# Performance work log

Hardware: AMD Instinct MI355X
Metric: run time of the kernel (lower is better)

Reference implementation:

```python
"""Hybrid autoregressive decoder trunk (YOCO-style dual path), 4 layers.

Layers 0..DEPTH//2-1 (self-decoder): S5 complex-diagonal state-space mixer + squared-ReLU MLP.
After the last S5 layer (including its MLP) one shared K/V (both differential branches) is
projected from the residual stream; layers DEPTH//2..DEPTH-1 (cross-decoder) run causal
differential attention against that single K/V with their own query projections.
A single T5 relative-position bias table (32 buckets x heads) is shared by all attention layers.
Every sub-layer uses sandwich RMSNorm (pre and post); the post-norm output is added to the residual.

Input  x: (BATCH, SEQ, D_MODEL) float32
Output  : (BATCH, SEQ, D_MODEL)
"""
import math
import jax, jax.numpy as jnp
from jax import lax

D_MODEL = 1024
BATCH = 4
SEQ = 8192
DEPTH = 4

N_SSM_LAYERS = DEPTH // 2
N_ATTN_LAYERS = DEPTH - N_SSM_LAYERS
SSM_GROUP = 16
SSM_GROUPS = D_MODEL // SSM_GROUP
SSM_STATE = 64
DT_MIN = 1e-3
DT_MAX = 1e-1
HEAD_DIM = 64
V_DIM = 2 * HEAD_DIM
N_HEADS = D_MODEL // (2 * HEAD_DIM)
QK_WIDTH = N_HEADS * 2 * HEAD_DIM
V_WIDTH = N_HEADS * V_DIM
D_FF = 4 * D_MODEL
NUM_BUCKETS = 32
MAX_DISTANCE = 128
Q_BLOCK = 128
NORM_EPS = 1e-6
NEG_INF = -1e30


def _rms_norm(x, gain):
    xf = x.astype(jnp.float32)
    y = xf * lax.rsqrt(jnp.mean(xf * xf, axis=-1, keepdims=True) + NORM_EPS)
    return (y * gain.astype(jnp.float32)).astype(x.dtype)


def _sq_relu_mlp(h, w_up, w_down):
    a = jax.nn.relu(h @ w_up)
    return (a * a) @ w_down


def _complex_linear_combine(left, right):
    a_re1, a_im1, b_re1, b_im1 = left
    a_re2, a_im2, b_re2, b_im2 = right
    a_re = a_re1 * a_re2 - a_im1 * a_im2
    a_im = a_re1 * a_im2 + a_im1 * a_re2
    b_re = a_re2 * b_re1 - a_im2 * b_im1 + b_re2
    b_im = a_re2 * b_im1 + a_im2 * b_re1 + b_im2
    return (a_re, a_im, b_re, b_im)


def _s5_mixer(h, w_in, a_re, a_im, log_dt, b_re, b_im, c_re, c_im, d_skip, w_glu):
    bsz, seqlen, _ = h.shape
    u = (h @ w_in).astype(jnp.float32).reshape(bsz, seqlen, SSM_GROUPS, SSM_GROUP)
    dt = jnp.exp(log_dt.astype(jnp.float32))[:, None]
    lr = a_re.astype(jnp.float32)
    li = a_im.astype(jnp.float32)
    mag = jnp.exp(lr * dt)
    ab_re = mag * jnp.cos(li * dt)
    ab_im = mag * jnp.sin(li * dt)
    den = lr * lr + li * li
    coef_re = ((ab_re - 1.0) * lr + ab_im * li) / den
    coef_im = (ab_im * lr - (ab_re - 1.0) * li) / den
    br = b_re.astype(jnp.float32)
    bi = b_im.astype(jnp.float32)
    bb_re = coef_re[..., None] * br - coef_im[..., None] * bi
    bb_im = coef_re[..., None] * bi + coef_im[..., None] * br
    bu_re = jnp.einsum('blgc,gpc->blgp', u, bb_re)
    bu_im = jnp.einsum('blgc,gpc->blgp', u, bb_im)
    a_seq_re = jnp.broadcast_to(ab_re, (1, seqlen, SSM_GROUPS, SSM_STATE))
    a_seq_im = jnp.broadcast_to(ab_im, (1, seqlen, SSM_GROUPS, SSM_STATE))
    _, _, s_re, s_im = lax.associative_scan(
        _complex_linear_combine, (a_seq_re, a_seq_im, bu_re, bu_im), axis=1)
    y = (jnp.einsum('blgp,gcp->blgc', s_re, c_re.astype(jnp.float32))
         - jnp.einsum('blgp,gcp->blgc', s_im, c_im.astype(jnp.float32)))
    y = y + d_skip.astype(jnp.float32).reshape(SSM_GROUPS, SSM_GROUP) * u
    y = jax.nn.gelu(y.reshape(bsz, seqlen, D_MODEL)).astype(h.dtype)
    val, gate = jnp.split(y @ w_glu, 2, axis=-1)
    return val * jax.nn.sigmoid(gate)


def _shared_kv(x, kv_norm, w_kv):
    bsz, seqlen, _ = x.shape
    kv = _rms_norm(x, kv_norm) @ w_kv
    k = kv[..., :QK_WIDTH].reshape(bsz, seqlen, N_HEADS, 2, HEAD_DIM)
    v = kv[..., QK_WIDTH:].reshape(bsz, seqlen, N_HEADS, V_DIM)
    k1 = jnp.transpose(k[..., 0, :], (0, 2, 1, 3))
    k2 = jnp.transpose(k[..., 1, :], (0, 2, 1, 3))
    v = jnp.transpose(v, (0, 2, 1, 3))
    return k1, k2, v


def _t5_bucket(rel):
    n = jnp.maximum(rel, 0)
    max_exact = NUM_BUCKETS // 2
    large = max_exact + (jnp.log(jnp.maximum(n, max_exact).astype(jnp.float32) / max_exact)
                         / math.log(MAX_DISTANCE / max_exact)
                         * (NUM_BUCKETS - max_exact)).astype(jnp.int32)
    large = jnp.minimum(large, NUM_BUCKETS - 1)
    return jnp.where(n < max_exact, n, large)


def _block_probs(q, k, bias, causal, scale):
    s = jnp.einsum('bhqd,bhkd->bhqk', q, k).astype(jnp.float32) * scale + bias
    return jax.nn.softmax(jnp.where(causal, s, NEG_INF), axis=-1)


def _diff_attention_mixer(h, k1, k2, v, w_q, lq1, lk1, lq2, lk2, head_norm, w_o,
                          rel_bias, lam_init):
    bsz, seqlen, _ = h.shape
    q = (h @ w_q).reshape(bsz, seqlen, N_HEADS, 2, HEAD_DIM)
    q1 = jnp.transpose(q[..., 0, :], (0, 2, 1, 3))
    q2 = jnp.transpose(q[..., 1, :], (0, 2, 1, 3))
    lam = (jnp.exp(jnp.sum(lq1.astype(jnp.float32) * lk1.astype(jnp.float32)))
           - jnp.exp(jnp.sum(lq2.astype(jnp.float32) * lk2.astype(jnp.float32)))
           + lam_init)
    scale = HEAD_DIM ** -0.5
    table = rel_bias.astype(jnp.float32)
    blocks = []
    for start in range(0, seqlen, Q_BLOCK):
        end = start + Q_BLOCK
        rel = jnp.arange(start, end)[:, None] - jnp.arange(end)[None, :]
        causal = rel >= 0
        bias = jnp.transpose(table[_t5_bucket(rel)], (2, 0, 1))
        p1 = _block_probs(q1[:, :, start:end], k1[:, :, :end], bias, causal, scale)
        p2 = _block_probs(q2[:, :, start:end], k2[:, :, :end], bias, causal, scale)
        w = p1 - lam * p2
        blocks.append(jnp.einsum('bhqk,bhkv->bhqv', w, v[:, :, :end].astype(jnp.float32)))
    o = jnp.concatenate(blocks, axis=2)
    o = o * lax.rsqrt(jnp.mean(o * o, axis=-1, keepdims=True) + NORM_EPS)
    o = o * head_norm.astype(jnp.float32) * (1.0 - lam_init)
    o = jnp.transpose(o, (0, 2, 1, 3)).reshape(bsz, seqlen, V_WIDTH).astype(h.dtype)
    return o @ w_o


def setup_inputs(seed: int = 0) -> dict:
    key = jax.random.key(seed)
    ks = jax.random.split(key, 32)
    f32 = jnp.float32

    def nrm(k, shape, scale):
        return jax.random.normal(k, shape, f32) * scale

    def gain(k, shape):
        return 1.0 + nrm(k, shape, 0.05)

    na, nb = N_SSM_LAYERS, N_ATTN_LAYERS
    x = nrm(ks[0], (BATCH, SEQ, D_MODEL), 1.0)
    norm_mixer_pre = gain(ks[1], (DEPTH, D_MODEL))
    norm_mixer_post = gain(ks[2], (DEPTH, D_MODEL))
    norm_mlp_pre = gain(ks[3], (DEPTH, D_MODEL))
    norm_mlp_post = gain(ks[4], (DEPTH, D_MODEL))
    mlp_w_up = nrm(ks[5], (DEPTH, D_MODEL, D_FF), D_MODEL ** -0.5)
    mlp_w_down = nrm(ks[6], (DEPTH, D_FF, D_MODEL), D_FF ** -0.5)
    ssm_w_in = nrm(ks[7], (na, D_MODEL, D_MODEL), D_MODEL ** -0.5)
    ssm_a_re = -0.5 + nrm(ks[8], (na, SSM_GROUPS, SSM_STATE), 0.01)
    ssm_a_im = (math.pi * jnp.arange(SSM_STATE, dtype=f32))[None, None, :] \
        + nrm(ks[9], (na, SSM_GROUPS, SSM_STATE), 0.01)
    ssm_log_dt = jax.random.uniform(ks[10], (na, SSM_GROUPS), f32,
                                    minval=math.log(DT_MIN), maxval=math.log(DT_MAX))
    ssm_b_re = nrm(ks[11], (na, SSM_GROUPS, SSM_STATE, SSM_GROUP), SSM_GROUP ** -0.5)
    ssm_b_im = nrm(ks[12], (na, SSM_GROUPS, SSM_STATE, SSM_GROUP), SSM_GROUP ** -0.5)
    ssm_c_re = nrm(ks[13], (na, SSM_GROUPS, SSM_GROUP, SSM_STATE), SSM_STATE ** -0.5)
    ssm_c_im = nrm(ks[14], (na, SSM_GROUPS, SSM_GROUP, SSM_STATE), SSM_STATE ** -0.5)
    ssm_d = nrm(ks[15], (na, D_MODEL), 1.0)
    ssm_w_glu = nrm(ks[16], (na, D_MODEL, 2 * D_MODEL), D_MODEL ** -0.5)
    kv_norm = gain(ks[17], (D_MODEL,))
    w_kv = nrm(ks[18], (D_MODEL, QK_WIDTH + V_WIDTH), D_MODEL ** -0.5)
    attn_w_q = nrm(ks[19], (nb, D_MODEL, QK_WIDTH), D_MODEL ** -0.5)
    attn_lambda_q1 = nrm(ks[20], (nb, HEAD_DIM), 0.1)
    attn_lambda_k1 = nrm(ks[21], (nb, HEAD_DIM), 0.1)
    attn_lambda_q2 = nrm(ks[22], (nb, HEAD_DIM), 0.1)
    attn_lambda_k2 = nrm(ks[23], (nb, HEAD_DIM), 0.1)
    attn_head_norm = gain(ks[24], (nb, V_DIM))
    attn_w_o = nrm(ks[25], (nb, V_WIDTH, D_MODEL), V_WIDTH ** -0.5)
    rel_bias = nrm(ks[26], (NUM_BUCKETS, N_HEADS), 0.3)
    return {"x": x,
            "norm_mixer_pre": norm_mixer_pre, "norm_mixer_post": norm_mixer_post,
            "norm_mlp_pre": norm_mlp_pre, "norm_mlp_post": norm_mlp_post,
            "mlp_w_up": mlp_w_up, "mlp_w_down": mlp_w_down,
            "ssm_w_in": ssm_w_in, "ssm_a_re": ssm_a_re, "ssm_a_im": ssm_a_im,
            "ssm_log_dt": ssm_log_dt, "ssm_b_re": ssm_b_re, "ssm_b_im": ssm_b_im,
            "ssm_c_re": ssm_c_re, "ssm_c_im": ssm_c_im, "ssm_d": ssm_d,
            "ssm_w_glu": ssm_w_glu,
            "kv_norm": kv_norm, "w_kv": w_kv,
            "attn_w_q": attn_w_q, "attn_lambda_q1": attn_lambda_q1,
            "attn_lambda_k1": attn_lambda_k1, "attn_lambda_q2": attn_lambda_q2,
            "attn_lambda_k2": attn_lambda_k2, "attn_head_norm": attn_head_norm,
            "attn_w_o": attn_w_o, "rel_bias": rel_bias}


def reference(x, norm_mixer_pre, norm_mixer_post, norm_mlp_pre, norm_mlp_post,
              mlp_w_up, mlp_w_down,
              ssm_w_in, ssm_a_re, ssm_a_im, ssm_log_dt, ssm_b_re, ssm_b_im,
              ssm_c_re, ssm_c_im, ssm_d, ssm_w_glu,
              kv_norm, w_kv,
              attn_w_q, attn_lambda_q1, attn_lambda_k1, attn_lambda_q2, attn_lambda_k2,
              attn_head_norm, attn_w_o, rel_bias):
    k1 = k2 = v = None
    for layer in range(DEPTH):
        h = _rms_norm(x, norm_mixer_pre[layer])
        if layer < N_SSM_LAYERS:
            i = layer
            mix = _s5_mixer(h, ssm_w_in[i], ssm_a_re[i], ssm_a_im[i], ssm_log_dt[i],
                            ssm_b_re[i], ssm_b_im[i], ssm_c_re[i], ssm_c_im[i],
                            ssm_d[i], ssm_w_glu[i])
        else:
            if layer == N_SSM_LAYERS:
                k1, k2, v = _shared_kv(x, kv_norm, w_kv)
            j = layer - N_SSM_LAYERS
            lam_init = 0.8 - 0.6 * math.exp(-0.3 * layer)
            mix = _diff_attention_mixer(h, k1, k2, v, attn_w_q[j],
                                        attn_lambda_q1[j], attn_lambda_k1[j],
                                        attn_lambda_q2[j], attn_lambda_k2[j],
                                        attn_head_norm[j], attn_w_o[j], rel_bias, lam_init)
        x = x + _rms_norm(mix, norm_mixer_post[layer])
        h = _rms_norm(x, norm_mlp_pre[layer])
        x = x + _rms_norm(_sq_relu_mlp(h, mlp_w_up[layer], mlp_w_down[layer]),
                          norm_mlp_post[layer])
    return x
```

## Files before the change

kernel.hip:

```cpp
#include <hip/hip_runtime.h>
#include <hip/hip_cooperative_groups.h>
#include <cstdio>
#include <cstdint>
namespace cg = cooperative_groups;

#define LAS __attribute__((address_space(3)))
typedef unsigned short bf16_t;
typedef short bf16x8 __attribute__((ext_vector_type(8)));
typedef float f32x4 __attribute__((ext_vector_type(4)));
typedef float f32x16 __attribute__((ext_vector_type(16)));
typedef unsigned u32x4 __attribute__((ext_vector_type(4)));
typedef unsigned u32x2 __attribute__((ext_vector_type(2)));

constexpr int TOK = 32768, DM = 1024, FF = 4096, SEQ = 8192;
constexpr int NG = 64, GS = 16, NP = 64;
constexpr int CL = 32;
constexpr int NCH = TOK / CL;
constexpr int UGP = CL * GS + 2 * NP;
constexpr float EPS = 1e-6f;
constexpr float LOG2E = 1.4426950408889634f;

constexpr size_t MiB = 1u << 20;
constexpr size_t WS_BIAS = 0;
constexpr size_t WS_SCAL = 4096;
constexpr size_t WS_LAML = 8192;
constexpr size_t WS_BAR = 131072;
constexpr size_t WS_UP23 = 1 * MiB;
constexpr size_t WS_DN23 = 17 * MiB;
constexpr size_t WS_KVW = 33 * MiB;
constexpr size_t WS_QW = 37 * MiB;
constexpr size_t WS_OW = 41 * MiB;
constexpr size_t WS_UP01 = 45 * MiB;
constexpr size_t WS_DN01 = 61 * MiB;
constexpr size_t WS_WIN = 77 * MiB;
constexpr size_t WS_GLU = 81 * MiB;
constexpr size_t WS_TM = 89 * MiB;
constexpr size_t WS_SIN = 169 * MiB;
constexpr size_t WS_K = 45 * MiB;
constexpr size_t WS_VT = 109 * MiB;
constexpr size_t WS_HM = 186 * MiB;
constexpr size_t WS_ACT = 250 * MiB;
constexpr size_t WS_UG = WS_ACT;
constexpr size_t WS_Z = WS_ACT + 80 * MiB;
constexpr size_t WS_YG = WS_ACT + 112 * MiB;
constexpr size_t WS_Q = WS_ACT;
constexpr size_t WS_ON = WS_ACT + 64 * MiB;
constexpr size_t WS_HKV = WS_ACT + 128 * MiB;
constexpr size_t WS_OB = WS_ACT + 128 * MiB;
constexpr size_t WS_END = 506 * MiB;

constexpr int LDS_BYTES = 147456;
#ifndef REPEAT_MASK
#define REPEAT_MASK 0
#endif

__device__ __forceinline__ unsigned cvt_pk_bf16(float lo, float hi) { unsigned r; asm("v_cvt_pk_bf16_f32 %0, %1, %2" : "=v"(r) : "v"(lo), "v"(hi)); return r; }
__device__ __forceinline__ float bf_lo(unsigned w) { return __uint_as_float(w << 16); }
__device__ __forceinline__ float bf_hi(unsigned w) { return __uint_as_float(w & 0xffff0000u); }
__device__ __forceinline__ float fexp2(float x) { return __builtin_amdgcn_exp2f(x); }
__device__ __forceinline__ float frcp(float x) { return __builtin_amdgcn_rcpf(x); }
__device__ __forceinline__ float max3f(float a, float b, float c) { float r; asm("v_max3_f32 %0, %1, %2, %3" : "=v"(r) : "v"(a), "v"(b), "v"(c)); return r; }
__device__ __forceinline__ float max2f(float a, float b) { float r; asm("v_max_f32_e32 %0, %1, %2" : "=v"(r) : "v"(a), "v"(b)); return r; }
__device__ __forceinline__ int opaque_tid() { int t_ = threadIdx.x; asm volatile("" : "+v"(t_)); return t_; }
__device__ __forceinline__ float wave_sum(float v) {
#pragma unroll
    for (int o = 32; o >= 1; o >>= 1) v += __shfl_xor(v, o);
    return v;
}
__device__ __forceinline__ float gelu_tanh(float y) {
    const float t = y * (1.5957691216057308f + 0.07135481627f * y * y);
    return y * frcp(1.0f + fexp2(-t * LOG2E));
}

namespace pg8 {
constexpr int BM = 256, BK = 64, HALF = 128, HTB = HALF * BK * 2, STAGE_BYTES = 8 * HTB;
__host__ __device__ __forceinline__ int lds_byte(int r, int c) { const int st = (r >> 4) * 2 + (c >> 5), rr = r & 15, cc = c & 31, ob = rr * 64 + cc * 2; return st * 1024 + (ob ^ (((ob >> 9) & 1) << 5)); }
__host__ __device__ __forceinline__ void stage_rc(int b, int& R, int& C) { const int st = b / 1024, sb = b % 1024, swz = sb ^ (((sb >> 9) & 1) << 5); R = (st >> 1) * 16 + swz / 64; C = (st & 1) * 32 + (swz % 64) / 2; }
__host__ __device__ __forceinline__ int perm32(int rho) { const int n = rho >> 4, i = rho & 15; return 8 * (i >> 2) + 4 * n + (i & 3); }

struct Unit { int pm, pn, arow, brow; };
enum { ORD_STATIC = 0, ORD_Z = 1, ORD_Y = 2 };
enum { EPI_STORE = 0, EPI_RELU2 = 1, EPI_GLU = 2, EPI_UG = 3, EPI_Z = 4, EPI_Y = 5, EPI_VT = 6 };
struct Job { const bf16_t* A; const bf16_t* Bt; int lda, ldb, K, ord, M, N, epi, ldc; float scale; void* O; const void* x1; const void* x2; };

__device__ __forceinline__ bool next_unit(const Job& jb, int G, int bx, int vc, int i, Unit& u) {
    if (jb.ord == ORD_STATIC) {
        const int nM = jb.M / BM, nN = jb.N / BM, nwg = nM * nN;
        const long L = (long)i * G + bx; if (L >= nwg) return false;
        int wgid = (int)L; { const int q = nwg / 8, r = nwg % 8, xcd = wgid % 8, off = wgid / 8; wgid = (xcd < r ? xcd * (q + 1) : r * (q + 1) + (xcd - r) * q) + off; }
        const int nig = 8 * nN, gid = wgid / nig, fm = gid * 8, gsz = (nM - fm) < 8 ? (nM - fm) : 8;
        u.pm = fm + ((wgid % nig) % gsz); u.pn = (wgid % nig) / gsz; u.arow = u.pm * BM; u.brow = u.pn * BM; return true;
    } else if (jb.ord == ORD_Z) {
        const int L = i * G + vc; if (L >= NG * 4) return false; u.pm = L; u.pn = 0; u.arow = L * BM; u.brow = (L >> 2) * 128; return true;
    } else {
        const int L = i * G + vc; if (L >= NG * 8) return false; const int g = L >> 3, r = L & 7; u.pm = g * 4 + (r >> 1); u.pn = g * 2 + (r & 1); u.arow = u.pm * BM; u.brow = u.pn * BM; return true;
    }
}

typedef f32x4 Acc[2][2][4][2];
__device__ __forceinline__ u32x4 pack8(const f32x4 v0, const f32x4 v1) { u32x4 w; w.x = cvt_pk_bf16(v0[0], v0[1]); w.y = cvt_pk_bf16(v0[2], v0[3]); w.z = cvt_pk_bf16(v1[0], v1[1]); w.w = cvt_pk_bf16(v1[2], v1[3]); return w; }

__device__ __forceinline__ void epilogue(const Job& jb, const Acc& acc, const Unit& u) {
    int t_ = threadIdx.x; asm volatile("" : "+v"(t_));
    const int wid_ = __builtin_amdgcn_readfirstlane(t_ >> 6), wr = wid_ >> 2, wc = wid_ & 3, fr = t_ & 15, fq = (t_ & 63) >> 4;
    const int row0 = u.pm * BM + wr * 64 + fr;
#ifdef EPI_MASK
    const int epi_ = ((1 << jb.epi) & EPI_MASK) ? jb.epi : 0;
#else
    const int epi_ = jb.epi;
#endif
    if (epi_ == EPI_STORE || epi_ == EPI_RELU2) {
        bf16_t* O = (bf16_t*)jb.O; const int col0 = u.pn * BM + wc * 32 + 8 * fq; const bool r2 = epi_ == EPI_RELU2; const float scale = jb.scale;
#pragma unroll
        for (int ai = 0; ai < 2; ++ai)
#pragma unroll
            for (int m = 0; m < 4; ++m) { bf16_t* rowp = O + (size_t)(row0 + ai * HALF + m * 16) * jb.ldc + col0;
#pragma unroll
                for (int bj = 0; bj < 2; ++bj) { f32x4 v0 = acc[ai][bj][m][0], v1 = acc[ai][bj][m][1];
                    if (r2) {
#pragma unroll
                        for (int e = 0; e < 4; ++e) { const float a = fmaxf(v0[e], 0.f), b = fmaxf(v1[e], 0.f); v0[e] = a * a; v1[e] = b * b; } }
                    v0 = v0 * scale; v1 = v1 * scale;
                    *(u32x4*)(rowp + bj * HALF) = pack8(v0, v1); } }
    } else if (epi_ == EPI_GLU) {
        bf16_t* O = (bf16_t*)jb.O; const int col0 = u.pn * HALF + wc * 32 + 8 * fq;
#pragma unroll
        for (int ai = 0; ai < 2; ++ai)
#pragma unroll
            for (int m = 0; m < 4; ++m) { bf16_t* rowp = O + (size_t)(row0 + ai * HALF + m * 16) * DM + col0;
                f32x4 o0, o1;
#pragma unroll
                for (int e = 0; e < 4; ++e) { o0[e] = acc[ai][0][m][0][e] * frcp(1.0f + fexp2(-acc[ai][1][m][0][e] * LOG2E)); o1[e] = acc[ai][0][m][1][e] * frcp(1.0f + fexp2(-acc[ai][1][m][1][e] * LOG2E)); }
                *(u32x4*)rowp = pack8(o0, o1); }
    } else if (epi_ == EPI_UG) {
        bf16_t* Ug = (bf16_t*)jb.O;
#pragma unroll
        for (int ai = 0; ai < 2; ++ai)
#pragma unroll
            for (int m = 0; m < 4; ++m) { const int tok = row0 + ai * HALF + m * 16;
#pragma unroll
                for (int bj = 0; bj < 2; ++bj) { const int g = u.pn * 16 + bj * 8 + wc * 2 + (fq >> 1);
                    *(u32x4*)(Ug + ((size_t)(g * NCH + (tok >> 5)) * UGP + (tok & 31) * 16 + (fq & 1) * 8)) = pack8(acc[ai][bj][m][0], acc[ai][bj][m][1]); } }
    } else if (epi_ == EPI_Z) {
        float* Z = (float*)jb.O; const int col0 = wc * 32 + 8 * fq;
#pragma unroll
        for (int ai = 0; ai < 2; ++ai)
#pragma unroll
            for (int m = 0; m < 4; ++m) { float* p = Z + (size_t)(row0 + ai * HALF + m * 16) * 128 + col0;
                *(f32x4*)p = acc[ai][0][m][0]; *(f32x4*)(p + 4) = acc[ai][0][m][1]; }
    } else if (epi_ == EPI_VT) {
        bf16_t* O = (bf16_t*)jb.O; const int col0 = u.pn * BM + wc * 32 + 8 * fq;
#pragma unroll
        for (int ai = 0; ai < 2; ++ai)
#pragma unroll
            for (int m = 0; m < 4; ++m) { const int row = row0 + ai * HALF + m * 16;
#pragma unroll
                for (int bj = 0; bj < 2; ++bj) { const int col = col0 + bj * HALF;
                    const size_t off = ((size_t)(((col >> 13) * 8 + (row >> 7)) * 128 + ((col & 8191) >> 6)) << 13) + (row & 127) * 64 + (col & 63);
                    *(u32x4*)(O + off) = pack8(acc[ai][bj][m][0], acc[ai][bj][m][1]); } }
    } else {
        const bf16_t* Ug = (const bf16_t*)jb.x1; const float* dsk = (const float*)jb.x2; bf16_t* YG = (bf16_t*)jb.O;
        const int g = u.pm >> 2, n0 = (u.pm & 3) * BM + wr * 64 + fr, c0 = (u.pn & 1) * BM + wc * 32 + 8 * fq;
        const int co0 = (fq & 1) * 8;
        const f32x4 d0 = *(const f32x4*)(dsk + g * 16 + co0), d1 = *(const f32x4*)(dsk + g * 16 + co0 + 4);
#pragma unroll
        for (int ai = 0; ai < 2; ++ai)
#pragma unroll
            for (int m = 0; m < 4; ++m) { const int n = n0 + ai * HALF + m * 16;
#pragma unroll
                for (int bj = 0; bj < 2; ++bj) { const int cc = c0 + bj * HALF, j = cc >> 4;
                    const u32x4 uu = *(const u32x4*)(Ug + ((size_t)(g * NCH + n) * UGP + cc));
                    const f32x4 v0 = acc[ai][bj][m][0], v1 = acc[ai][bj][m][1];
                    f32x4 y0, y1;
                    y0[0] = v0[0] + d0[0] * bf_lo(uu.x); y0[1] = v0[1] + d0[1] * bf_hi(uu.x); y0[2] = v0[2] + d0[2] * bf_lo(uu.y); y0[3] = v0[3] + d0[3] * bf_hi(uu.y);
                    y1[0] = v1[0] + d1[0] * bf_lo(uu.z); y1[1] = v1[1] + d1[1] * bf_hi(uu.z); y1[2] = v1[2] + d1[2] * bf_lo(uu.w); y1[3] = v1[3] + d1[3] * bf_hi(uu.w);
#pragma unroll
                    for (int e = 0; e < 4; ++e) { y0[e] = gelu_tanh(y0[e]); y1[e] = gelu_tanh(y1[e]); }
                    *(u32x4*)(YG + ((size_t)(n * CL + j) * DM + g * 16 + co0)) = pack8(y0, y1); } }
    }
}

__device__ __forceinline__ void gemm_phase(LAS unsigned char* lds, const Job& g, const int G, const int bx, const int vc, const int tid_unused) {
    const int tid = opaque_tid(); (void)tid_unused;
    const int wid = __builtin_amdgcn_readfirstlane(tid >> 6), lane = tid & 63, wr = wid >> 2, wc = wid & 3, fr = lane & 15, fq = lane >> 4;
    const int K = g.K, nt = K / BK;
    unsigned voffA[2], voffB[2];
#pragma unroll
    for (int i = 0; i < 2; ++i) { int R, C; stage_rc(tid * 16 + i * 8192, R, C); const int Rb = (R & ~31) + perm32(R & 31);
        voffA[i] = (unsigned)(R * g.lda + C) * 2u; voffB[i] = (unsigned)(Rb * g.ldb + C) * 2u; }
    const size_t kstep = (size_t)(BK * 2);
    const size_t hstepA = (size_t)HALF * g.lda * 2, hstepB = (size_t)HALF * g.ldb * 2;
    const size_t rowA = (size_t)g.lda * 2, rowB = (size_t)g.ldb * 2;
    const unsigned ldsw = (unsigned)wid * 1024u;
    const int aoff = lds_byte(wr * 64 + fr, fq * 8), boff = lds_byte(wc * 32 + fr, fq * 8);
#define PG8_SA(b, h) (((b) * 2 + (h)) * HTB)
#define PG8_SB(b, h) ((4 + (b) * 2 + (h)) * HTB)
#define PG8_STAGE(bufoff, gbase, voff) do { _Pragma("unroll") for (int _i = 0; _i < 2; ++_i) \
        __builtin_amdgcn_global_load_lds((const unsigned*)((const char*)(gbase) + (voff)[_i]), (LAS unsigned*)(lds + (bufoff) + ldsw + _i * 8192), 16, 0, 0); } while (0)
#define PG8_LDA(dst, b, h) do { _Pragma("unroll") for (int m = 0; m < 4; ++m) _Pragma("unroll") for (int k = 0; k < 2; ++k) dst[m][k] = *(const LAS bf16x8*)(lds + PG8_SA(b, h) + aoff + m * 2048 + k * 1024); } while (0)
#define PG8_LDB(dst, b, h) do { _Pragma("unroll") for (int n = 0; n < 2; ++n) _Pragma("unroll") for (int k = 0; k < 2; ++k) dst[n][k] = *(const LAS bf16x8*)(lds + PG8_SB(b, h) + boff + n * 2048 + k * 1024); } while (0)
#define PG8_MMA(ai, bj, At, Bt) do { __builtin_amdgcn_s_setprio(1); _Pragma("unroll") for (int m = 0; m < 4; ++m) _Pragma("unroll") for (int n = 0; n < 2; ++n) _Pragma("unroll") for (int k = 0; k < 2; ++k) \
        acc[ai][bj][m][n] = __builtin_amdgcn_mfma_f32_16x16x32_bf16(Bt[n][k], At[m][k], acc[ai][bj][m][n], 0, 0, 0); __builtin_amdgcn_s_setprio(0); } while (0)
#define PG8_WAIT_V(n) asm volatile("s_waitcnt vmcnt(" #n ")" ::: "memory")
#define PG8_WAIT_L(n) asm volatile("s_waitcnt lgkmcnt(" #n ")" ::: "memory")
#define PG8_BAR __builtin_amdgcn_s_barrier()
#define PG8_SCHED __builtin_amdgcn_sched_barrier(0)
    Unit cur, nxt; int ui = 0;
    if (!next_unit(g, G, bx, vc, 0, cur)) return;
    Acc acc;
#pragma unroll
    for (int a = 0; a < 2; ++a)
#pragma unroll
        for (int b = 0; b < 2; ++b)
#pragma unroll
            for (int m = 0; m < 4; ++m)
#pragma unroll
                for (int n = 0; n < 2; ++n) acc[a][b][m][n] = (f32x4){0.f, 0.f, 0.f, 0.f};
    bf16x8 At[4][2], B0[2][2], B1[2][2];
    const char* cA = (const char*)g.A + (size_t)cur.arow * rowA; const char* cB = (const char*)g.Bt + (size_t)cur.brow * rowB;
    PG8_STAGE(PG8_SB(0, 0), cB, voffB); PG8_STAGE(PG8_SB(0, 1), cB + hstepB, voffB); PG8_STAGE(PG8_SA(0, 0), cA, voffA); PG8_STAGE(PG8_SA(0, 1), cA + hstepA, voffA);
    if (wr == 1) PG8_BAR;
    PG8_WAIT_V(2); PG8_BAR;
    PG8_STAGE(PG8_SB(1, 0), cB + kstep, voffB); PG8_STAGE(PG8_SA(1, 0), cA + kstep, voffA); PG8_STAGE(PG8_SB(1, 1), cB + hstepB + kstep, voffB);
    PG8_WAIT_V(6); PG8_BAR;
    for (;;) {
        const bool has_next = next_unit(g, G, bx, vc, ui + 1, nxt);
        const char* nA = has_next ? (const char*)g.A + (size_t)nxt.arow * rowA : cA; const char* nB = has_next ? (const char*)g.Bt + (size_t)nxt.brow * rowB : cB;
        for (int t = 0; t < nt; t += 2) {
            const bool last = (t == nt - 2);
            const char* a1 = cA + (size_t)(t + 1) * kstep;
            const char* a2 = last ? nA : cA + (size_t)(t + 2) * kstep; const char* b2 = last ? nB : cB + (size_t)(t + 2) * kstep;
            const char* a3 = a2 + kstep; const char* b3 = b2 + kstep;
            PG8_LDB(B0, 0, 0); PG8_LDB(B1, 0, 1); PG8_SCHED; PG8_LDA(At, 0, 0); PG8_STAGE(PG8_SA(1, 1), a1 + hstepA, voffA);
            PG8_WAIT_V(8); PG8_WAIT_L(0); PG8_BAR; PG8_MMA(0, 0, At, B0); PG8_MMA(0, 1, At, B1); PG8_BAR; PG8_SCHED;
            PG8_LDA(At, 0, 1); PG8_STAGE(PG8_SB(0, 0), b2, voffB); PG8_STAGE(PG8_SB(0, 1), b2 + hstepB, voffB); PG8_STAGE(PG8_SA(0, 0), a2, voffA);
            PG8_WAIT_V(8); PG8_WAIT_L(0); PG8_BAR; PG8_MMA(1, 0, At, B0); PG8_MMA(1, 1, At, B1); PG8_BAR; PG8_SCHED;
            PG8_LDB(B0, 1, 0); PG8_LDB(B1, 1, 1); PG8_SCHED; PG8_LDA(At, 1, 0); PG8_STAGE(PG8_SA(0, 1), a2 + hstepA, voffA);
            PG8_WAIT_V(8); PG8_WAIT_L(0); PG8_BAR; PG8_MMA(0, 0, At, B0); PG8_MMA(0, 1, At, B1); PG8_BAR; PG8_SCHED;
            PG8_LDA(At, 1, 1); PG8_STAGE(PG8_SB(1, 0), b3, voffB); PG8_STAGE(PG8_SB(1, 1), b3 + hstepB, voffB); PG8_STAGE(PG8_SA(1, 0), a3, voffA);
            PG8_WAIT_V(8); PG8_WAIT_L(0); PG8_BAR; PG8_MMA(1, 0, At, B0); PG8_MMA(1, 1, At, B1); PG8_BAR; PG8_SCHED;
        }
        if (wr == 0) PG8_BAR;
        epilogue(g, acc, cur);
        if (!has_next) break;
#pragma unroll
        for (int a = 0; a < 2; ++a)
#pragma unroll
            for (int b = 0; b < 2; ++b)
#pragma unroll
                for (int m = 0; m < 4; ++m)
#pragma unroll
                    for (int n = 0; n < 2; ++n) acc[a][b][m][n] = (f32x4){0.f, 0.f, 0.f, 0.f};
        cur = nxt; cA = nA; cB = nB; ++ui;
        if (wr == 1) PG8_BAR;
    }
    PG8_WAIT_V(0);
    PG8_BAR;
#undef PG8_SA
#undef PG8_SB
#undef PG8_STAGE
#undef PG8_LDA
#undef PG8_LDB
#undef PG8_MMA
#undef PG8_WAIT_V
#undef PG8_WAIT_L
#undef PG8_BAR
#undef PG8_SCHED
}
}

#define XB_TMO      128
#define XB_XCNT(j)  (256  + 64 * (j))
#define XB_XSUB(j)  (1280 + 64 * (j))
#define XB_XGEN(j)  (2304 + 64 * (j))
#define XB_TOP      3328
#define XB_TOPGEN   3392
#define XCD_BAR_WORDS 3456
#define XB_SPIN_CAP (1u << 22)
__device__ __forceinline__ unsigned xb_ld(unsigned* p)              { return __hip_atomic_load(p, __ATOMIC_RELAXED, __HIP_MEMORY_SCOPE_AGENT); }
__device__ __forceinline__ unsigned xb_add(unsigned* p, unsigned v) { return __hip_atomic_fetch_add(p, v, __ATOMIC_RELAXED, __HIP_MEMORY_SCOPE_AGENT); }
__device__ __forceinline__ unsigned xb_xcc_id() { return (unsigned)__builtin_amdgcn_s_getreg((3 << 11) | 20) & 0xFu; }
#define XB_SPIN(cond, bar) do { unsigned _sp = 0; while (cond) { __builtin_amdgcn_s_sleep(1); \
    if ((++_sp & 255u) == 0u) { if (xb_ld(&(bar)[XB_TMO])) break; if (_sp > XB_SPIN_CAP) { atomicAdd(&(bar)[XB_TMO], 1u); break; } } } } while (0)
struct XcdBarrier { unsigned* bar; unsigned x; volatile LAS unsigned* st; };
__device__ __forceinline__ XcdBarrier xcd_barrier_post(unsigned* bar, volatile LAS unsigned* st) {
    XcdBarrier b; b.bar = bar; b.x = xb_xcc_id(); b.st = st;
    if (threadIdx.x == 0) (void)xb_add(&bar[XB_XCNT(b.x)], 1u);
    return b;
}
__device__ __forceinline__ void xcd_barrier_complete(unsigned* bar, unsigned x, unsigned& nloc, unsigned& nx) {
    const unsigned G = gridDim.x * gridDim.y * gridDim.z;
    unsigned sum, cnt, mine, sp = 0u;
    for (;;) {
        sum = 0u; cnt = 0u; mine = 0u;
#pragma unroll
        for (unsigned j = 0; j < 16; ++j) { const unsigned c = xb_ld(&bar[XB_XCNT(j)]); sum += c; cnt += (c > 0u) ? 1u : 0u; mine = (j == x) ? c : mine; }
        if (sum == G) break;
        __builtin_amdgcn_s_sleep(1);
        if ((++sp & 255u) == 0u) { if (xb_ld(&bar[XB_TMO])) break; if (sp > XB_SPIN_CAP) { atomicAdd(&bar[XB_TMO], 1u); break; } }
    }
    nloc = mine > 0u ? mine : 1u; nx = cnt > 0u ? cnt : 1u;
}
__device__ __forceinline__ void xcd_barrier(const XcdBarrier& b) {
    asm volatile("s_waitcnt vmcnt(0)" ::: "memory");
    __syncthreads();
    if (threadIdx.x == 0) {
        unsigned* bar = b.bar;
        __builtin_amdgcn_s_waitcnt(0);
        unsigned nloc = b.st[0], nx = b.st[1];
        if (nloc == 0u) { xcd_barrier_complete(bar, b.x, nloc, nx); b.st[0] = nloc; b.st[1] = nx; }
        const unsigned old = xb_add(&bar[XB_XSUB(b.x)], 1u);
        const unsigned gen = old / nloc;
        if (old + 1u == (gen + 1u) * nloc) {
            __builtin_amdgcn_fence(__ATOMIC_RELEASE, "agent");
            asm volatile("s_waitcnt vmcnt(0)" ::: "memory");
            const unsigned og = xb_add(&bar[XB_TOP], 1u);
            const unsigned tg = og / nx;
            if (og + 1u == (tg + 1u) * nx) xb_add(&bar[XB_TOPGEN], 1u);
            else XB_SPIN(xb_ld(&bar[XB_TOPGEN]) == tg, bar);
            __builtin_amdgcn_fence(__ATOMIC_ACQUIRE, "agent");
            xb_add(&bar[XB_XGEN(b.x)], 1u);
            asm volatile("s_waitcnt vmcnt(0)" ::: "memory");
        } else {
            XB_SPIN(xb_ld(&bar[XB_XGEN(b.x)]) == gen, bar);
            __builtin_amdgcn_fence(__ATOMIC_ACQUIRE, "agent");
            asm volatile("s_waitcnt vmcnt(0)" ::: "memory");
        }
    }
    __syncthreads();
}

struct Params {
    const float* in[27];
    float* out;
    unsigned char* ws;
};

struct Ctx { LAS unsigned char* lds; int tid, lane, wid, G, bx, vc; };

__device__ __forceinline__ bool wdesc(int i, const Params& p, const float*& src, bf16_t*& dst, int& K, int& N, int& glu) {
    unsigned char* ws = p.ws; glu = 0;
    if (i < 4) { src = p.in[5] + (size_t)i * DM * FF; dst = (bf16_t*)(ws + (i < 2 ? WS_UP01 : WS_UP23)) + (size_t)(i & 1) * DM * FF; K = DM; N = FF; return true; }
    if (i < 8) { const int l = i - 4; src = p.in[6] + (size_t)l * DM * FF; dst = (bf16_t*)(ws + (l < 2 ? WS_DN01 : WS_DN23)) + (size_t)(l & 1) * DM * FF; K = FF; N = DM; return true; }
    if (i < 10) { const int l = i - 8; src = p.in[7] + (size_t)l * DM * DM; dst = (bf16_t*)(ws + WS_WIN) + (size_t)l * DM * DM; K = DM; N = DM; return true; }
    if (i < 12) { const int l = i - 10; src = p.in[16] + (size_t)l * DM * 2 * DM; dst = (bf16_t*)(ws + WS_GLU) + (size_t)l * DM * 2 * DM; K = DM; N = 2 * DM; glu = 1; return true; }
    if (i < 13) { src = p.in[18]; dst = (bf16_t*)(ws + WS_KVW); K = DM; N = 2 * DM; return true; }
    if (i < 15) { const int l = i - 13; src = p.in[19] + (size_t)l * DM * DM; dst = (bf16_t*)(ws + WS_QW) + (size_t)l * DM * DM; K = DM; N = DM; return true; }
    if (i < 17) { const int l = i - 15; src = p.in[25] + (size_t)l * DM * DM; dst = (bf16_t*)(ws + WS_OW) + (size_t)l * DM * DM; K = DM; N = DM; return true; }
    return false;
}
__device__ __forceinline__ bool wlocate(int f, const Params& p, const float*& src, bf16_t*& dst, int& K, int& N, int& n0, int& k0, int& sc0) {
    int base = 0;
    for (int i = 0; ; ++i) {
        int glu;
        if (!wdesc(i, p, src, dst, K, N, glu)) return false;
        const int ntk = K >> 6, nt = ntk * (N >> 6);
        if (f < base + nt) { const int t = f - base; n0 = (t / ntk) << 6; k0 = (t % ntk) << 6;
            sc0 = glu ? (((n0 >> 7) & 1) * DM + (n0 >> 8) * 128 + (n0 & 127)) : n0; return true; }
        base += nt;
    }
}
constexpr int NCONV_TILES = 11264;
__device__ void convert_weights(const Ctx& c, const Params& p) {
    LAS float* T = (LAS float*)c.lds;
    int f, fstep, fend;
    if (c.G == 256) { if (c.bx < 128) { f = c.bx; fstep = 128; fend = 128 * 38; } else { f = 128 * 38 + (c.bx - 128); fstep = 128; fend = NCONV_TILES; } }
    else { f = c.bx; fstep = c.G; fend = NCONV_TILES; }
    const float* src; bf16_t* dst; int K, N, n0, k0, sc0;
    bool have = (f < fend) && wlocate(f, p, src, dst, K, N, n0, k0, sc0);
    f32x4 v0, v1;
    const int ctid = opaque_tid(); const int kk = ctid >> 4, c4 = (ctid & 15) * 4;
    if (have) { v0 = *(const f32x4*)(src + (size_t)(k0 + kk) * N + sc0 + c4); v1 = *(const f32x4*)(src + (size_t)(k0 + 32 + kk) * N + sc0 + c4); }
    int par = 0;
    while (have) {
        const f32x4 a0 = v0, a1 = v1; bf16_t* cdst = dst; const int cK = K, cn0 = n0, ck0 = k0;
        f += fstep;
        have = (f < fend) && wlocate(f, p, src, dst, K, N, n0, k0, sc0);
        if (have) { v0 = *(const f32x4*)(src + (size_t)(k0 + kk) * N + sc0 + c4); v1 = *(const f32x4*)(src + (size_t)(k0 + 32 + kk) * N + sc0 + c4); }
        LAS float* Tb = T + par * (64 * 65);
        Tb[(c4 + 0) * 65 + kk] = a0[0]; Tb[(c4 + 1) * 65 + kk] = a0[1]; Tb[(c4 + 2) * 65 + kk] = a0[2]; Tb[(c4 + 3) * 65 + kk] = a0[3];
        Tb[(c4 + 0) * 65 + 32 + kk] = a1[0]; Tb[(c4 + 1) * 65 + 32 + kk] = a1[1]; Tb[(c4 + 2) * 65 + 32 + kk] = a1[2]; Tb[(c4 + 3) * 65 + 32 + kk] = a1[3];
        __syncthreads();
        { const int nn = ctid >> 3, k8 = (ctid & 7) * 8; const LAS float* r = Tb + nn * 65 + k8;
          u32x4 w; w.x = cvt_pk_bf16(r[0], r[1]); w.y = cvt_pk_bf16(r[2], r[3]); w.z = cvt_pk_bf16(r[4], r[5]); w.w = cvt_pk_bf16(r[6], r[7]);
          *(u32x4*)(cdst + (size_t)(cn0 + nn) * cK + ck0 + k8) = w; }
        par ^= 1;
    }
    __syncthreads();
}

__device__ void ssm_tables(const Ctx& c, const Params& p, int layer, int g) {
    LAS float* lamp = (LAS float*)c.lds;
    LAS float* bbar = lamp + 33 * 64 * 2;
    LAS float* ccp = bbar + 64 * 16 * 2;
    LAS float* Kt = ccp + 16 * 64 * 2;
    LAS float* coef = Kt + 32 * 256;
    const int tid = opaque_tid();
    const size_t lg = (size_t)layer * NG + g;
    if (tid < 64) {
        const int pp = tid;
        const float dt = expf(p.in[10][lg]);
        const float lr = p.in[8][lg * NP + pp], li = p.in[9][lg * NP + pp];
        const float mag = expf(lr * dt), ar = mag * cosf(li * dt), ai = mag * sinf(li * dt);
        const float den = lr * lr + li * li;
        coef[pp * 2] = ((ar - 1.0f) * lr + ai * li) / den; coef[pp * 2 + 1] = (ai * lr - (ar - 1.0f) * li) / den;
        float pr = 1.0f, pi = 0.0f; asm volatile("" : "+v"(pr), "+v"(pi));
        for (int k = 0; k <= 32; ++k) { lamp[(k * 64 + pp) * 2] = pr; lamp[(k * 64 + pp) * 2 + 1] = pi; const float nr = pr * ar - pi * ai, ni = pr * ai + pi * ar; pr = nr; pi = ni; }
        float* lamL = (float*)(p.ws + WS_LAML) + (lg * NP + pp) * 2;
        lamL[0] = lamp[(32 * 64 + pp) * 2]; lamL[1] = lamp[(32 * 64 + pp) * 2 + 1];
    }
    __syncthreads();
    for (int e = tid; e < 1024; e += 512) {
        const int pp = e >> 4, cc = e & 15;
        const float br = p.in[11][lg * 1024 + e], bi = p.in[12][lg * 1024 + e], cr = coef[pp * 2], ci = coef[pp * 2 + 1];
        bbar[e * 2] = cr * br - ci * bi; bbar[e * 2 + 1] = cr * bi + ci * br;
        ccp[e * 2] = p.in[13][lg * 1024 + e]; ccp[e * 2 + 1] = p.in[14][lg * 1024 + e];
        (void)cc;
    }
    __syncthreads();
    {
        const int k = tid >> 4, co = tid & 15;
        float acc16[16];
#pragma unroll
        for (int q = 0; q < 16; ++q) acc16[q] = 0.f;
        for (int pp = 0; pp < 64; ++pp) {
            const float lr = lamp[(k * 64 + pp) * 2], li = lamp[(k * 64 + pp) * 2 + 1], cr = ccp[(co * 64 + pp) * 2], ci = ccp[(co * 64 + pp) * 2 + 1];
            const float wr = cr * lr - ci * li, wi = cr * li + ci * lr;
            const LAS f32x4* bb = (const LAS f32x4*)(bbar + pp * 32);
#pragma unroll
            for (int q = 0; q < 8; ++q) { const f32x4 b = bb[q]; acc16[2 * q] += wr * b[0] - wi * b[1]; acc16[2 * q + 1] += wr * b[2] - wi * b[3]; }
        }
#pragma unroll
        for (int q = 0; q < 16; ++q) Kt[(k * 16 + co) * 16 + q] = acc16[q];
    }
    __syncthreads();
    bf16_t* Tm = (bf16_t*)(p.ws + WS_TM) + (size_t)layer * NG * 512 * UGP + (size_t)g * 512 * UGP;
    for (int e = tid; e < 512 * 80; e += 512) {
        const int row = e / 80, ch = e % 80, j = row >> 4, co = row & 15;
        float v[8];
        if (ch < 64) { const int i = ch >> 1, ci0 = (ch & 1) * 8;
#pragma unroll
            for (int q = 0; q < 8; ++q) v[q] = (i <= j) ? Kt[((j - i) * 16 + co) * 16 + ci0 + q] : 0.f;
        } else { const int p0 = (ch - 64) * 8;
#pragma unroll
            for (int q = 0; q < 8; ++q) { const int pq = p0 + q, pp = pq & 63;
                const float lr = lamp[((j + 1) * 64 + pp) * 2], li = lamp[((j + 1) * 64 + pp) * 2 + 1], cr = ccp[(co * 64 + pp) * 2], ci = ccp[(co * 64 + pp) * 2 + 1];
                v[q] = pq < 64 ? (cr * lr - ci * li) : -(cr * li + ci * lr); }
        }
        u32x4 w; w.x = cvt_pk_bf16(v[0], v[1]); w.y = cvt_pk_bf16(v[2], v[3]); w.z = cvt_pk_bf16(v[4], v[5]); w.w = cvt_pk_bf16(v[6], v[7]);
        *(u32x4*)(Tm + (size_t)row * UGP + ch * 8) = w;
    }
    bf16_t* Sin = (bf16_t*)(p.ws + WS_SIN) + (size_t)layer * NG * 128 * 512 + (size_t)g * 128 * 512;
    for (int e = tid; e < 128 * 64; e += 512) {
        const int row = e >> 6, ch = e & 63, pp = row & 63, i = ch >> 1, ci0 = (ch & 1) * 8;
        const float lr = lamp[((31 - i) * 64 + pp) * 2], li = lamp[((31 - i) * 64 + pp) * 2 + 1];
        float v[8];
#pragma unroll
        for (int q = 0; q < 8; ++q) { const float br = bbar[(pp * 16 + ci0 + q) * 2], bi = bbar[(pp * 16 + ci0 + q) * 2 + 1]; v[q] = row < 64 ? (lr * br - li * bi) : (lr * bi + li * br); }
        u32x4 w; w.x = cvt_pk_bf16(v[0], v[1]); w.y = cvt_pk_bf16(v[2], v[3]); w.z = cvt_pk_bf16(v[4], v[5]); w.w = cvt_pk_bf16(v[6], v[7]);
        *(u32x4*)(Sin + (size_t)row * 512 + ch * 8) = w;
    }
    __syncthreads();
}

__device__ void small_tables(const Ctx& c, const Params& p) {
    float* bt = (float*)(p.ws + WS_BIAS);
    const int stid = opaque_tid();
    for (int e = stid; e < 8 * 128; e += 512) {
        const int h = e >> 7, n = e & 127;
        int bk = n;
        if (n >= 16) { const int th[16] = {16, 19, 21, 24, 27, 31, 35, 40, 46, 52, 59, 67, 77, 87, 99, 113}; bk = 15;
#pragma unroll
            for (int q = 0; q < 16; ++q) bk += (n >= th[q]) ? 1 : 0; }
        bt[e] = (p.in[26][bk * 8 + h] - p.in[26][31 * 8 + h]) * LOG2E;
    }
    if (stid < 2) {
        const int j = stid; float s1 = 0.f, s2 = 0.f;
        for (int q = 0; q < 64; ++q) { s1 += p.in[20][j * 64 + q] * p.in[21][j * 64 + q]; s2 += p.in[22][j * 64 + q] * p.in[23][j * 64 + q]; }
        const float li = 0.8f - 0.6f * expf(-0.3f * (float)(j + 2));
        float* sc = (float*)(p.ws + WS_SCAL) + j * 4;
        sc[0] = expf(s1) - expf(s2) + li; sc[1] = 1.0f - li; sc[2] = 0.f; sc[3] = 0.f;
    }
}

__device__ void norm_phase(const Ctx& c, const float* xin, float* xout, const bf16_t* mix, const float* gpost, const float* gpre, bf16_t* hout, const float* gkv, bf16_t* hkv) {
    const int tid_ = opaque_tid(), lane = tid_ & 63, wid_ = __builtin_amdgcn_readfirstlane(tid_ >> 6);
    for (int r0 = (wid_ * c.G + c.bx) * 4; r0 < TOK; r0 += 8 * c.G * 4) {
        f32x4 xv[4][4]; u32x4 mw[4][2];
#pragma unroll
        for (int rr = 0; rr < 4; ++rr)
#pragma unroll
            for (int k = 0; k < 2; ++k) { const float* xp = xin + (size_t)(r0 + rr) * DM + k * 512 + lane * 8; xv[rr][2 * k] = *(const f32x4*)xp; xv[rr][2 * k + 1] = *(const f32x4*)(xp + 4); }
        if (mix) {
#pragma unroll
            for (int rr = 0; rr < 4; ++rr)
#pragma unroll
                for (int k = 0; k < 2; ++k) mw[rr][k] = *(const u32x4*)(mix + (size_t)(r0 + rr) * DM + k * 512 + lane * 8);
        }
#pragma unroll
        for (int rr = 0; rr < 4; ++rr) {
            const int row = r0 + rr;
            float x[16];
#pragma unroll
            for (int q = 0; q < 4; ++q)
#pragma unroll
                for (int e = 0; e < 4; ++e) x[q * 4 + e] = xv[rr][q][e];
            if (mix) {
                float mv[16]; float ss = 0.f;
#pragma unroll
                for (int k = 0; k < 2; ++k) { const u32x4 w = mw[rr][k];
                    mv[k * 8 + 0] = bf_lo(w.x); mv[k * 8 + 1] = bf_hi(w.x); mv[k * 8 + 2] = bf_lo(w.y); mv[k * 8 + 3] = bf_hi(w.y); mv[k * 8 + 4] = bf_lo(w.z); mv[k * 8 + 5] = bf_hi(w.z); mv[k * 8 + 6] = bf_lo(w.w); mv[k * 8 + 7] = bf_hi(w.w); }
#pragma unroll
                for (int e = 0; e < 16; ++e) ss += mv[e] * mv[e];
                ss = wave_sum(ss);
                const float rs = rsqrtf(ss * (1.0f / DM) + EPS);
#pragma unroll
                for (int k = 0; k < 2; ++k) { const float* gp = gpost + k * 512 + lane * 8; const f32x4 ga = *(const f32x4*)gp, gb = *(const f32x4*)(gp + 4);
#pragma unroll
                    for (int e = 0; e < 4; ++e) { x[k * 8 + e] += mv[k * 8 + e] * rs * ga[e]; x[k * 8 + 4 + e] += mv[k * 8 + 4 + e] * rs * gb[e]; }
                    float* xo = xout + (size_t)row * DM + k * 512 + lane * 8;
                    *(f32x4*)xo = (f32x4){x[k * 8 + 0], x[k * 8 + 1], x[k * 8 + 2], x[k * 8 + 3]}; *(f32x4*)(xo + 4) = (f32x4){x[k * 8 + 4], x[k * 8 + 5], x[k * 8 + 6], x[k * 8 + 7]}; }
            }
            if (gpre) {
                float ss = 0.f;
#pragma unroll
                for (int e = 0; e < 16; ++e) ss += x[e] * x[e];
                ss = wave_sum(ss);
                const float rs = rsqrtf(ss * (1.0f / DM) + EPS);
#pragma unroll
                for (int k = 0; k < 2; ++k) { const float* gp = gpre + k * 512 + lane * 8; const f32x4 ga = *(const f32x4*)gp, gb = *(const f32x4*)(gp + 4);
                    u32x4 w; w.x = cvt_pk_bf16(x[k * 8 + 0] * rs * ga[0], x[k * 8 + 1] * rs * ga[1]); w.y = cvt_pk_bf16(x[k * 8 + 2] * rs * ga[2], x[k * 8 + 3] * rs * ga[3]);
                    w.z = cvt_pk_bf16(x[k * 8 + 4] * rs * gb[0], x[k * 8 + 5] * rs * gb[1]); w.w = cvt_pk_bf16(x[k * 8 + 6] * rs * gb[2], x[k * 8 + 7] * rs * gb[3]);
                    *(u32x4*)(hout + (size_t)row * DM + k * 512 + lane * 8) = w;
                    if (gkv) { const float* kp = gkv + k * 512 + lane * 8; const f32x4 ka = *(const f32x4*)kp, kb = *(const f32x4*)(kp + 4);
                        u32x4 w2; w2.x = cvt_pk_bf16(x[k * 8 + 0] * rs * ka[0], x[k * 8 + 1] * rs * ka[1]); w2.y = cvt_pk_bf16(x[k * 8 + 2] * rs * ka[2], x[k * 8 + 3] * rs * ka[3]);
                        w2.z = cvt_pk_bf16(x[k * 8 + 4] * rs * kb[0], x[k * 8 + 5] * rs * kb[1]); w2.w = cvt_pk_bf16(x[k * 8 + 6] * rs * kb[2], x[k * 8 + 7] * rs * kb[3]);
                        *(u32x4*)(hkv + (size_t)row * DM + k * 512 + lane * 8) = w2; } }
            }
        }
    }
}

__device__ void scan_phase(const Ctx& c, const Params& p, int layer) {
    const float* Z = (const float*)(p.ws + WS_Z); bf16_t* Ug = (bf16_t*)(p.ws + WS_UG);
    const float* lamL = (const float*)(p.ws + WS_LAML) + (size_t)layer * NG * NP * 2;
    const int tid_ = opaque_tid(), wid_ = __builtin_amdgcn_readfirstlane(tid_ >> 6);
    for (int pr = wid_ * c.G + c.bx; pr < 4 * NG; pr += 8 * c.G) {
        const int b = pr >> 6, g = pr & 63, pp = tid_ & 63;
        const float lr = lamL[(g * NP + pp) * 2], li = lamL[(g * NP + pp) * 2 + 1];
        float sr = 0.f, si = 0.f;
        const size_t row0 = (size_t)g * NCH + b * 256;
#pragma unroll 8
        for (int ch = 0; ch < 256; ++ch) {
            const float zr = Z[(row0 + ch) * 128 + pp], zi = Z[(row0 + ch) * 128 + 64 + pp];
            bf16_t* o = Ug + (row0 + ch) * UGP + 512 + pp;
            const unsigned w = cvt_pk_bf16(sr, si);
            o[0] = (bf16_t)(w & 0xffffu); o[64] = (bf16_t)(w >> 16);
            const float nr = lr * sr - li * si + zr, ni = lr * si + li * sr + zi; sr = nr; si = ni;
        }
    }
}

__device__ void scan_after_z(const Ctx& c, const Params& p, int layer) {
    asm volatile("s_waitcnt vmcnt(0)" ::: "memory"); __syncthreads();
    __builtin_amdgcn_fence(__ATOMIC_ACQUIRE, "agent");
    asm volatile("s_waitcnt vmcnt(0)" ::: "memory");
    const float* Z = (const float*)(p.ws + WS_Z); bf16_t* Ug = (bf16_t*)(p.ws + WS_UG);
    const float* lamL = (const float*)(p.ws + WS_LAML) + (size_t)layer * NG * NP * 2;
    const int tid_ = opaque_tid(), wid_ = __builtin_amdgcn_readfirstlane(tid_ >> 6), pp = tid_ & 63;
    for (int i = wid_; ; i += 8) {
        const int L = i * c.G + c.vc; if (L >= 4 * NG) break;
        const int g = L >> 2, b = L & 3;
        const float lr = lamL[(g * NP + pp) * 2], li = lamL[(g * NP + pp) * 2 + 1];
        float sr = 0.f, si = 0.f;
        const size_t row0 = (size_t)g * NCH + b * 256;
#pragma unroll 8
        for (int ch = 0; ch < 256; ++ch) {
            const float zr = Z[(row0 + ch) * 128 + pp], zi = Z[(row0 + ch) * 128 + 64 + pp];
            bf16_t* o = Ug + (row0 + ch) * UGP + 512 + pp;
            const unsigned w = cvt_pk_bf16(sr, si);
            o[0] = (bf16_t)(w & 0xffffu); o[64] = (bf16_t)(w >> 16);
            const float nr = lr * sr - li * si + zr, ni = lr * si + li * sr + zi; sr = nr; si = ni;
        }
    }
}

#define ATTN_DMA(gp, ldsoff) __builtin_amdgcn_global_load_lds((const unsigned*)(gp), (LAS unsigned*)(lds + (ldsoff)), 16, 0, 0)
#define ATTN_PV(PB, VBASE) do { \
    bf16x8 fa__[8], fb__[8]; \
    _Pragma("unroll") for (int q_ = 0; q_ < 8; ++q_) fa__[q_] = *(LAS const bf16x8*)((VBASE) + (q_ >> 2) * 4096 + vo[q_ & 3]); \
    __builtin_amdgcn_sched_barrier(0); \
    _Pragma("unroll") for (int q_ = 0; q_ < 8; ++q_) fb__[q_] = *(LAS const bf16x8*)((VBASE) + (2 + (q_ >> 2)) * 4096 + vo[q_ & 3]); \
    _Pragma("unroll") for (int q_ = 0; q_ < 8; ++q_) o[q_ & 1] = __builtin_amdgcn_mfma_f32_32x32x16_bf16(fa__[(q_ & 1) * 4 + (q_ >> 1)], PB[q_ >> 1], o[q_ & 1], 0, 0, 0); \
    __builtin_amdgcn_sched_barrier(0); \
    _Pragma("unroll") for (int q_ = 0; q_ < 8; ++q_) o[2 + (q_ & 1)] = __builtin_amdgcn_mfma_f32_32x32x16_bf16(fb__[(q_ & 1) * 4 + (q_ >> 1)], PB[q_ >> 1], o[2 + (q_ & 1)], 0, 0, 0); \
    __builtin_amdgcn_sched_barrier(0); } while (0)
#define ATTN_QK(P0, P1, KB) do { \
    bf16x8 kf_[4]; \
    _Pragma("unroll") for (int d0 = 0; d0 < 4; ++d0) kf_[d0] = *(LAS const bf16x8*)((KB) + ko[d0]); \
    __builtin_amdgcn_sched_barrier(0); \
    P0 = __builtin_amdgcn_mfma_f32_32x32x16_bf16(kf_[0], qf[0], negm, 0, 0, 0); \
    _Pragma("unroll") for (int d0 = 1; d0 < 4; ++d0) P0 = __builtin_amdgcn_mfma_f32_32x32x16_bf16(kf_[d0], qf[d0], P0, 0, 0, 0); \
    __builtin_amdgcn_sched_barrier(0); \
    _Pragma("unroll") for (int d0 = 0; d0 < 4; ++d0) kf_[d0] = *(LAS const bf16x8*)((KB) + 4096 + ko[d0]); \
    __builtin_amdgcn_sched_barrier(0); \
    P1 = __builtin_amdgcn_mfma_f32_32x32x16_bf16(kf_[0], qf[0], negm, 0, 0, 0); \
    _Pragma("unroll") for (int d0 = 1; d0 < 4; ++d0) P1 = __builtin_amdgcn_mfma_f32_32x32x16_bf16(kf_[d0], qf[d0], P1, 0, 0, 0); \
    __builtin_amdgcn_sched_barrier(0); } while (0)
#define ATTN_BAND(P0, P1, DD) do { \
    __builtin_amdgcn_sched_barrier(0); \
    _Pragma("unroll") for (int r = 0; r < 16; ++r) { const int d0_ = (DD) - (16 * (r >> 3) + (r & 7)); P0[r] += btab[1 + min(max(d0_, -1), 127)]; } \
    __builtin_amdgcn_sched_barrier(0); \
    _Pragma("unroll") for (int r = 0; r < 16; ++r) { const int d1_ = (DD) - 32 - (16 * (r >> 3) + (r & 7)); P1[r] += btab[1 + min(max(d1_, -1), 127)]; } \
    __builtin_amdgcn_sched_barrier(0); } while (0)
#define ATTN_EXP(P0, P1, PB) do { \
    float ls0_ = 0.f, ls1_ = 0.f; \
    _Pragma("unroll") for (int r = 0; r < 16; ++r) { P0[r] = fexp2(P0[r]); P1[r] = fexp2(P1[r]); ls0_ += P0[r]; ls1_ += P1[r]; } \
    lrun += ls0_ + ls1_; \
    _Pragma("unroll") for (int q = 0; q < 2; ++q) { u32x4 w0_, w1_; \
        w0_.x = cvt_pk_bf16(P0[q * 8 + 0], P0[q * 8 + 1]); w0_.y = cvt_pk_bf16(P0[q * 8 + 2], P0[q * 8 + 3]); w0_.z = cvt_pk_bf16(P0[q * 8 + 4], P0[q * 8 + 5]); w0_.w = cvt_pk_bf16(P0[q * 8 + 6], P0[q * 8 + 7]); \
        w1_.x = cvt_pk_bf16(P1[q * 8 + 0], P1[q * 8 + 1]); w1_.y = cvt_pk_bf16(P1[q * 8 + 2], P1[q * 8 + 3]); w1_.z = cvt_pk_bf16(P1[q * 8 + 4], P1[q * 8 + 5]); w1_.w = cvt_pk_bf16(P1[q * 8 + 6], P1[q * 8 + 7]); \
        PB[q] = __builtin_bit_cast(bf16x8, w0_); PB[2 + q] = __builtin_bit_cast(bf16x8, w1_); } } while (0)
__device__ void attn_phase(const Ctx& c, const bf16_t* Q, const bf16_t* Kg, const bf16_t* Vt, bf16_t* OB, const float* biasT) {
    constexpr int KSUB = 8192, VSUB = 16384, STAGE = 49152, VS_OFF = 16384, BT_OFF = 98304;
    LAS unsigned char* lds = c.lds;
    LAS unsigned char* ldsr = lds; asm volatile("" : "+s"(ldsr) :: "memory");
    for (int itu = 0; ; ++itu) {
        const int L = itu * c.G + c.vc; if (L >= 2048) break;
        const int tid = opaque_tid(), lane = tid & 63, wid = __builtin_amdgcn_readfirstlane(tid >> 6), l31 = lane & 31, hi = lane >> 5;
        const int i7 = 7 - (L >> 8), trip = (L & 255) >> 2, j4 = L & 3;
        const int qb = (i7 & 1) ? (8 * (i7 >> 1) + 7 - j4) : (8 * (i7 >> 1) + j4);
        const int b = trip >> 4, h = (trip >> 1) & 7, br = trip & 1, q0 = qb * 256, NI = 2 * qb + 2;
        const int prow = (l31 & ~12) | ((l31 & 4) << 1) | ((l31 & 8) >> 1);
        const int kbase = prow * 128, krx = (prow >> 1) & 7;
        const int vbase = VS_OFF + l31 * 128, vx0 = hi ^ ((l31 >> 1) & 7);
        int ko[4], vo[4];
#pragma unroll
        for (int q = 0; q < 4; ++q) { ko[q] = (((q << 1) | hi) ^ krx) << 4; vo[q] = (vx0 ^ (q << 1)) << 4; }
        const int kr0 = 8 * wid + (lane >> 3), kc = (lane & 7) ^ ((kr0 >> 1) & 7);
        const int vr0 = 8 * wid + (lane >> 3), vcx = (lane & 7) ^ ((vr0 >> 1) & 7);
        const int dst0 = wid * 1024, dst1 = (wid + 8) * 1024;
        LAS const float* btab = (LAS const float*)(lds + BT_OFF);
        const size_t tokb = (size_t)b * SEQ;
        const bf16_t* kg = Kg + (tokb + kr0) * DM + h * 128 + br * 64 + kc * 8;
        const bf16_t* vg = Vt + ((size_t)((b * 8 + h) * 128) << 13) + vr0 * 64 + vcx * 8;
        const bf16_t* qp = Q + (tokb + q0 + wid * 32 + l31) * DM + h * 128 + br * 64 + hi * 8;
        bf16x8 qf[4];
#pragma unroll
        for (int d0 = 0; d0 < 4; ++d0) qf[d0] = *(const bf16x8*)(qp + d0 * 16);
        if (tid < 128) ((LAS float*)(lds + BT_OFF))[1 + tid] = biasT[h * 128 + tid];
        if (tid == 128) ((LAS float*)(lds + BT_OFF))[0] = -1e30f;
#pragma unroll
        for (int sb = 0; sb < 2; ++sb) {
            ATTN_DMA(kg + (size_t)sb * 64 * DM, sb * KSUB + dst0);
            ATTN_DMA(vg + (size_t)sb * 8192, VS_OFF + sb * VSUB + dst0); ATTN_DMA(vg + (size_t)sb * 8192 + 4096, VS_OFF + sb * VSUB + dst1);
        }
        f32x16 o[4], negm;
#pragma unroll
        for (int r = 0; r < 16; ++r) { o[0][r] = 0.f; o[1][r] = 0.f; o[2][r] = 0.f; o[3][r] = 0.f; negm[r] = 0.f; }
        float lrun = 0.f;
        const int qrow = q0 + wid * 32 + l31;
        for (int it = 0; it < NI; ++it) {
            const int st = it & 1, kt0 = it * 128;
            asm volatile("s_waitcnt vmcnt(0) lgkmcnt(0)\n\ts_barrier" ::: "memory");
            if (it + 1 < NI) { const int s2 = (st ^ 1) * STAGE;
#pragma unroll
                for (int sb = 0; sb < 2; ++sb) { const bf16_t* kn = kg + (size_t)(kt0 + 128 + sb * 64) * DM; const bf16_t* vn = vg + (size_t)((it + 1) * 2 + sb) * 8192;
                    ATTN_DMA(kn, s2 + sb * KSUB + dst0);
                    ATTN_DMA(vn, s2 + VS_OFF + sb * VSUB + dst0); ATTN_DMA(vn + 4096, s2 + VS_OFF + sb * VSUB + dst1); } }
            LAS const unsigned char* kbp = ldsr + st * STAGE + kbase;
            LAS const unsigned char* vbp = ldsr + st * STAGE + vbase;
#pragma unroll
            for (int sb = 0; sb < 2; ++sb) {
                f32x16 pa0, pa1;
                ATTN_QK(pa0, pa1, kbp + sb * KSUB);
                if (it >= NI - 3) { const int dd = qrow - kt0 - sb * 64 - 8 * hi; ATTN_BAND(pa0, pa1, dd); }
                float mxa = max3f(pa0[0], pa0[1], pa1[0]), mxb = max3f(pa0[2], pa0[3], pa1[1]); mxa = max3f(mxa, pa1[2], pa1[3]);
#pragma unroll
                for (int r = 4; r < 16; r += 4) { mxa = max3f(mxa, pa0[r], pa0[r + 1]); mxb = max3f(mxb, pa0[r + 2], pa0[r + 3]); mxa = max3f(mxa, pa1[r], pa1[r + 1]); mxb = max3f(mxb, pa1[r + 2], pa1[r + 3]); }
                float mx = max2f(mxa, mxb);
                { const auto rr_ = __builtin_amdgcn_permlane32_swap(__float_as_uint(mx), __float_as_uint(mx), false, false); mx = max2f(__uint_as_float(rr_[0]), __uint_as_float(rr_[1])); }
                if ((it == 0 && sb == 0) || __any(mx > 8.0f)) {
                    const float delta = (it == 0 && sb == 0) ? mx : fmaxf(mx, 0.f), alpha = fexp2(-delta); lrun *= alpha;
#pragma unroll
                    for (int r = 0; r < 16; ++r) { pa0[r] -= delta; pa1[r] -= delta; negm[r] -= delta; }
#pragma unroll
                    for (int q = 0; q < 4; ++q) o[q] = o[q] * alpha;
                }
                bf16x8 pk[4];
                ATTN_EXP(pa0, pa1, pk);
                ATTN_PV(pk, vbp + sb * VSUB);
            }
        }
        {
            const int te = opaque_tid(), le31 = te & 31, hie = (te & 63) >> 5, wide = __builtin_amdgcn_readfirstlane(te >> 6);
            const float inv = frcp(lrun + __shfl_xor(lrun, 32));
            bf16_t* op = OB + (size_t)br * TOK * DM + ((size_t)b * SEQ + q0 + wide * 32 + le31) * DM + h * 128;
#pragma unroll
            for (int blk = 0; blk < 4; ++blk)
#pragma unroll
                for (int r4 = 0; r4 < 4; ++r4) { const int dv = blk * 32 + 8 * r4 + 4 * hie;
                    u32x2 w; w.x = cvt_pk_bf16(o[blk][r4 * 4 + 0] * inv, o[blk][r4 * 4 + 1] * inv); w.y = cvt_pk_bf16(o[blk][r4 * 4 + 2] * inv, o[blk][r4 * 4 + 3] * inv);
                    *(u32x2*)(op + dv) = w; }
        }
        __syncthreads();
    }
}
#undef ATTN_PV
#undef ATTN_QK
#undef ATTN_BAND
#undef ATTN_EXP
#undef ATTN_DMA

__device__ void attn_combine(const Ctx& c, const bf16_t* OB, bf16_t* ON, const float* scal, const float* hn) {
    const int tid_ = opaque_tid(), lane = tid_ & 63, wid_ = __builtin_amdgcn_readfirstlane(tid_ >> 6);
    const float lam = scal[0], onem = scal[1];
    for (int r0 = (wid_ * c.G + c.bx) * 4; r0 < TOK; r0 += 8 * c.G * 4) {
        u32x4 a[4][2], bb[4][2];
#pragma unroll
        for (int rr = 0; rr < 4; ++rr)
#pragma unroll
            for (int k = 0; k < 2; ++k) { const size_t off = (size_t)(r0 + rr) * DM + k * 512 + lane * 8; a[rr][k] = *(const u32x4*)(OB + off); bb[rr][k] = *(const u32x4*)(OB + (size_t)TOK * DM + off); }
#pragma unroll
        for (int rr = 0; rr < 4; ++rr)
#pragma unroll
            for (int k = 0; k < 2; ++k) {
                const u32x4 x1 = a[rr][k], x2 = bb[rr][k];
                float v[8];
                v[0] = bf_lo(x1.x) - lam * bf_lo(x2.x); v[1] = bf_hi(x1.x) - lam * bf_hi(x2.x); v[2] = bf_lo(x1.y) - lam * bf_lo(x2.y); v[3] = bf_hi(x1.y) - lam * bf_hi(x2.y);
                v[4] = bf_lo(x1.z) - lam * bf_lo(x2.z); v[5] = bf_hi(x1.z) - lam * bf_hi(x2.z); v[6] = bf_lo(x1.w) - lam * bf_lo(x2.w); v[7] = bf_hi(x1.w) - lam * bf_hi(x2.w);
                float ss = 0.f;
#pragma unroll
                for (int e = 0; e < 8; ++e) ss += v[e] * v[e];
                ss += __shfl_xor(ss, 1); ss += __shfl_xor(ss, 2); ss += __shfl_xor(ss, 4); ss += __shfl_xor(ss, 8);
                const float rs = rsqrtf(ss * (1.0f / 128.0f) + EPS) * onem;
                const int dv = (lane & 15) * 8; const f32x4 g0 = *(const f32x4*)(hn + dv), g1 = *(const f32x4*)(hn + dv + 4);
                u32x4 w; w.x = cvt_pk_bf16(v[0] * rs * g0[0], v[1] * rs * g0[1]); w.y = cvt_pk_bf16(v[2] * rs * g0[2], v[3] * rs * g0[3]);
                w.z = cvt_pk_bf16(v[4] * rs * g1[0], v[5] * rs * g1[1]); w.w = cvt_pk_bf16(v[6] * rs * g1[2], v[7] * rs * g1[3]);
                *(u32x4*)(ON + (size_t)(r0 + rr) * DM + k * 512 + lane * 8) = w;
            }
    }
}

__global__ void __launch_bounds__(512, 2) yoco_fwd(Params p) {
    extern __shared__ __attribute__((aligned(16))) unsigned char lds_raw[];
    cg::grid_group grid = cg::this_grid();
    Ctx c; c.lds = (LAS unsigned char*)lds_raw; c.tid = threadIdx.x; c.lane = c.tid & 63; c.wid = __builtin_amdgcn_readfirstlane(c.tid >> 6);
    c.G = gridDim.x; c.bx = blockIdx.x; c.vc = (c.G % 8 == 0) ? (c.bx % 8) * (c.G / 8) + c.bx / 8 : c.bx;
    unsigned char* ws = p.ws;
    float* X = p.out;
    { volatile LAS unsigned* xst0 = (volatile LAS unsigned*)(c.lds + 131072); if (c.tid < 4) xst0[c.tid] = 0u; }
    __syncthreads();
    (void)xcd_barrier_post((unsigned*)(ws + WS_BAR), (volatile LAS unsigned*)(c.lds + 131072));
    bf16_t* HM = (bf16_t*)(ws + WS_HM); bf16_t* ACT = (bf16_t*)(ws + WS_ACT);
    bf16_t* UG = (bf16_t*)(ws + WS_UG); float* Zb = (float*)(ws + WS_Z); bf16_t* YG = (bf16_t*)(ws + WS_YG);
    bf16_t* Qb = (bf16_t*)(ws + WS_Q); bf16_t* ONb = (bf16_t*)(ws + WS_ON); bf16_t* HKV = (bf16_t*)(ws + WS_HKV);
    bf16_t* Kb = (bf16_t*)(ws + WS_K); bf16_t* Vtb = (bf16_t*)(ws + WS_VT);

    enum { K_PRO = 0, K_WIN = 1, K_Z = 2, K_SCAN = 3, K_Y = 4, K_GLU = 5, K_NORMA = 6, K_UP = 7, K_DOWN = 8, K_NORMB = 9, K_K = 10, K_VT = 11, K_Q = 12, K_ATTN = 13, K_O = 14, K_ACOMB = 15 };
    for (int ph = 0; ph < 37; ++ph) {
        int kind, layer;
        if (ph == 0) { kind = K_PRO; layer = 0; }
        else if (ph < 19) { layer = (ph - 1) / 9; kind = 1 + (ph - 1) % 9; }
        else { int k; if (ph < 29) { layer = 2; k = ph - 19; } else { layer = 3; k = ph - 27; }
            kind = k < 3 ? K_K + k : (k == 3 ? K_ATTN : (k == 4 ? K_ACOMB : (k == 5 ? K_O : K_NORMA + (k - 6)))); }
        const int j = layer & 1;
        if (kind == K_SCAN) continue;
        for (int rep = 0; rep < (((REPEAT_MASK >> kind) & 1) ? 2 : 1); ++rep) {
        { int t_ = threadIdx.x; asm volatile("" : "+v"(t_)); c.tid = t_; c.lane = t_ & 63; c.wid = __builtin_amdgcn_readfirstlane(t_ >> 6); }
        const bool is_gemm = (kind == K_WIN) | (kind == K_Z) | (kind == K_Y) | (kind == K_GLU) | (kind == K_UP) | (kind == K_DOWN) | (kind == K_K) | (kind == K_VT) | (kind == K_Q) | (kind == K_O);
        if (is_gemm) {
            pg8::Job jb; jb.lda = DM; jb.ldb = DM; jb.K = DM; jb.ord = pg8::ORD_STATIC; jb.M = TOK; jb.N = DM; jb.epi = pg8::EPI_STORE; jb.ldc = DM; jb.scale = 1.0f; jb.O = HM; jb.x1 = nullptr; jb.x2 = nullptr; jb.A = HM; jb.Bt = nullptr;
            switch (kind) {
            case K_WIN: jb.Bt = (const bf16_t*)(ws + WS_WIN) + (size_t)j * DM * DM; jb.epi = pg8::EPI_UG; jb.O = UG; break;
            case K_Z: jb.A = UG; jb.Bt = (const bf16_t*)(ws + WS_SIN) + (size_t)j * NG * 128 * 512; jb.lda = UGP; jb.ldb = 512; jb.K = 512; jb.ord = pg8::ORD_Z; jb.epi = pg8::EPI_Z; jb.O = Zb; break;
            case K_Y: jb.A = UG; jb.Bt = (const bf16_t*)(ws + WS_TM) + (size_t)j * NG * 512 * UGP; jb.lda = UGP; jb.ldb = UGP; jb.K = UGP; jb.ord = pg8::ORD_Y; jb.epi = pg8::EPI_Y; jb.O = YG; jb.x1 = UG; jb.x2 = p.in[15] + (size_t)j * DM; break;
            case K_GLU: jb.A = YG; jb.Bt = (const bf16_t*)(ws + WS_GLU) + (size_t)j * DM * 2 * DM; jb.N = 2 * DM; jb.epi = pg8::EPI_GLU; break;
            case K_UP: jb.Bt = (const bf16_t*)(ws + (layer < 2 ? WS_UP01 : WS_UP23)) + (size_t)j * DM * FF; jb.N = FF; jb.epi = pg8::EPI_RELU2; jb.O = ACT; jb.ldc = FF; break;
            case K_DOWN: jb.A = ACT; jb.Bt = (const bf16_t*)(ws + (layer < 2 ? WS_DN01 : WS_DN23)) + (size_t)j * DM * FF; jb.lda = FF; jb.ldb = FF; jb.K = FF; break;
            case K_K: jb.A = HKV; jb.Bt = (const bf16_t*)(ws + WS_KVW); jb.O = Kb; break;
            case K_VT: jb.A = (const bf16_t*)(ws + WS_KVW) + (size_t)DM * DM; jb.Bt = HKV; jb.M = DM; jb.N = TOK; jb.O = Vtb; jb.epi = pg8::EPI_VT; break;
            case K_Q: jb.Bt = (const bf16_t*)(ws + WS_QW) + (size_t)j * DM * DM; jb.O = Qb; jb.scale = 0.125f * LOG2E; break;
            default:   jb.A = ONb; jb.Bt = (const bf16_t*)(ws + WS_OW) + (size_t)j * DM * DM; break;
            }
#ifndef NO_GEMM
            pg8::gemm_phase(c.lds, jb, c.G, c.bx, c.vc, c.tid);
#endif
            if (kind == K_Z) scan_after_z(c, p, j);
        } else if (kind == K_NORMA || kind == K_NORMB || kind == K_PRO) {
            if (kind == K_PRO) {
#ifndef NO_TAB
                for (int u = c.bx; u < 2 * NG; u += c.G) ssm_tables(c, p, u >> 6, u & 63);
#endif
                if (c.bx == c.G - 1) small_tables(c, p);
#ifndef NO_CONV
                convert_weights(c, p);
#endif
            }
            const float* xin = X; float* xout = X; const bf16_t* mix = HM; const float* gpost; const float* gpre; const float* gkv = nullptr;
            if (kind == K_PRO) { xin = p.in[0]; xout = nullptr; mix = nullptr; gpost = nullptr; gpre = p.in[1]; }
            else if (kind == K_NORMA) { if (layer == 0) xin = p.in[0]; gpost = p.in[2] + layer * DM; gpre = p.in[3] + layer * DM; }
            else { gpost = p.in[4] + layer * DM; gpre = layer < 3 ? p.in[1] + (layer + 1) * DM : nullptr; if (layer == 1) gkv = p.in[17]; }
#ifndef NO_NORM
            norm_phase(c, xin, xout, mix, gpost, gpre, HM, gkv, HKV);
#endif
        } else if (kind == K_SCAN) {
#ifndef NO_SCAN
            scan_phase(c, p, j);
#endif
        } else if (kind == K_ACOMB) {
            attn_combine(c, (const bf16_t*)(ws + WS_OB), ONb, (const float*)(ws + WS_SCAL) + j * 4, p.in[24] + j * 128);
        } else {
#ifndef NO_ATTN
            attn_phase(c, Qb, Kb, Vtb, (bf16_t*)(ws + WS_OB), (const float*)(ws + WS_BIAS));
#endif
        }
        }
        if (!(kind == K_K || kind == K_VT || ph == 36)) { if (ph == 0) grid.sync(); else { XcdBarrier xb_; xb_.bar = (unsigned*)(ws + WS_BAR); xb_.x = xb_xcc_id(); xb_.st = (volatile LAS unsigned*)(c.lds + 131072); xcd_barrier(xb_); } }
    }
}

extern "C" void kernel_launch(void* const* d_in, const int* in_sizes, int n_in, void* d_out, int out_size, void* d_ws, size_t ws_size, hipStream_t stream) {
    static int grid_blocks = 0;
    if (grid_blocks == 0) {
        if (n_in != 27 || out_size != TOK * DM || ws_size < WS_END) { fprintf(stderr, "kernel_launch: unexpected shapes (n_in %d, out %d, ws %zu)\n", n_in, out_size, ws_size); grid_blocks = -1; return; }
        int dev = 0, cus = 0, per_cu = 0;
        hipGetDevice(&dev);
        hipDeviceGetAttribute(&cus, hipDeviceAttributeMultiprocessorCount, dev);
        if (hipFuncSetAttribute((const void*)yoco_fwd, hipFuncAttributeMaxDynamicSharedMemorySize, LDS_BYTES) != hipSuccess) { fprintf(stderr, "kernel_launch: hipFuncSetAttribute failed\n"); grid_blocks = -1; return; }
        if (hipOccupancyMaxActiveBlocksPerMultiprocessor(&per_cu, (const void*)yoco_fwd, 512, LDS_BYTES) != hipSuccess || per_cu < 1) { fprintf(stderr, "kernel_launch: occupancy query says %d\n", per_cu); per_cu = 1; }
        (void)hipGetLastError();
        grid_blocks = cus * 1;
    }
    if (grid_blocks < 0) return;
    Params p{};
    for (int i = 0; i < 27; ++i) p.in[i] = (const float*)d_in[i];
    p.out = (float*)d_out; p.ws = (unsigned char*)d_ws;
    if (hipMemsetAsync((char*)d_ws + WS_BAR, 0, 16384, stream) != hipSuccess) { fprintf(stderr, "kernel_launch: memset of barrier words failed\n"); return; }
    void* args[] = {&p};
    hipError_t e = hipLaunchCooperativeKernel((const void*)yoco_fwd, dim3(grid_blocks), dim3(512), args, LDS_BYTES, stream);
    if (e != hipSuccess) fprintf(stderr, "cooperative launch failed: %s (grid %d)\n", hipGetErrorString(e), grid_blocks);
}
```

Measured before the change: 6.168 ms.

## Fuse differential-attention combine and head norm into attention epilogue

Attention work units now cover both differential branches of a head in one block: waves 0-3 handle branch 1, waves 4-7 handle branch 2, over 128-row query blocks. The lambda-weighted difference, per-head RMSNorm and (1-lambda) scaling are applied in the epilogue through LDS, which removes the separate combine phase, its grid barrier and the two-branch intermediate buffer round trip. The K tile layout changes to 128 columns per row, shared by both branches. The residual stream is also stored as bf16 during the attention layer, reusing the K buffer region, to cut residual traffic; this adds rounding error and relies on the LDS layout and offsets having been reworked consistently.

Result: faster. 5.993 ms (-2.8%).

```diff
diff --git a/kernel.hip b/kernel.hip
--- a/kernel.hip
+++ b/kernel.hip
@@ -46,7 +46,6 @@
 constexpr size_t WS_Q = WS_ACT;
 constexpr size_t WS_ON = WS_ACT + 64 * MiB;
 constexpr size_t WS_HKV = WS_ACT + 128 * MiB;
-constexpr size_t WS_OB = WS_ACT + 128 * MiB;
 constexpr size_t WS_END = 506 * MiB;
 
 constexpr int LDS_BYTES = 147456;
@@ -483,14 +482,22 @@
     }
 }
 
-__device__ void norm_phase(const Ctx& c, const float* xin, float* xout, const bf16_t* mix, const float* gpost, const float* gpre, bf16_t* hout, const float* gkv, bf16_t* hkv) {
+__device__ void norm_phase(const Ctx& c, const void* xin_, int xin_f32, void* xout_, int xout_f32, const bf16_t* mix, const float* gpost, const float* gpre, bf16_t* hout, const float* gkv, bf16_t* hkv) {
+    const float* xin = (const float*)xin_; const bf16_t* xin16 = (const bf16_t*)xin_; float* xout = (float*)xout_; bf16_t* xout16 = (bf16_t*)xout_;
     const int tid_ = opaque_tid(), lane = tid_ & 63, wid_ = __builtin_amdgcn_readfirstlane(tid_ >> 6);
     for (int r0 = (wid_ * c.G + c.bx) * 4; r0 < TOK; r0 += 8 * c.G * 4) {
-        f32x4 xv[4][4]; u32x4 mw[4][2];
-#pragma unroll
-        for (int rr = 0; rr < 4; ++rr)
-#pragma unroll
-            for (int k = 0; k < 2; ++k) { const float* xp = xin + (size_t)(r0 + rr) * DM + k * 512 + lane * 8; xv[rr][2 * k] = *(const f32x4*)xp; xv[rr][2 * k + 1] = *(const f32x4*)(xp + 4); }
+        f32x4 xv[4][4]; u32x4 xw[4][2]; u32x4 mw[4][2];
+        if (xin_f32) {
+#pragma unroll
+            for (int rr = 0; rr < 4; ++rr)
+#pragma unroll
+                for (int k = 0; k < 2; ++k) { const float* xp = xin + (size_t)(r0 + rr) * DM + k * 512 + lane * 8; xv[rr][2 * k] = *(const f32x4*)xp; xv[rr][2 * k + 1] = *(const f32x4*)(xp + 4); }
+        } else {
+#pragma unroll
+            for (int rr = 0; rr < 4; ++rr)
+#pragma unroll
+                for (int k = 0; k < 2; ++k) xw[rr][k] = *(const u32x4*)(xin16 + (size_t)(r0 + rr) * DM + k * 512 + lane * 8);
+        }
         if (mix) {
 #pragma unroll
             for (int rr = 0; rr < 4; ++rr)
@@ -501,10 +508,16 @@
         for (int rr = 0; rr < 4; ++rr) {
             const int row = r0 + rr;
             float x[16];
-#pragma unroll
-            for (int q = 0; q < 4; ++q)
-#pragma unroll
-                for (int e = 0; e < 4; ++e) x[q * 4 + e] = xv[rr][q][e];
+            if (xin_f32) {
+#pragma unroll
+                for (int q = 0; q < 4; ++q)
+#pragma unroll
+                    for (int e = 0; e < 4; ++e) x[q * 4 + e] = xv[rr][q][e];
+            } else {
+#pragma unroll
+                for (int k = 0; k < 2; ++k) { const u32x4 w = xw[rr][k];
+                    x[k * 8 + 0] = bf_lo(w.x); x[k * 8 + 1] = bf_hi(w.x); x[k * 8 + 2] = bf_lo(w.y); x[k * 8 + 3] = bf_hi(w.y); x[k * 8 + 4] = bf_lo(w.z); x[k * 8 + 5] = bf_hi(w.z); x[k * 8 + 6] = bf_lo(w.w); x[k * 8 + 7] = bf_hi(w.w); }
+            }
             if (mix) {
                 float mv[16]; float ss = 0.f;
 #pragma unroll
@@ -518,8 +531,11 @@
                 for (int k = 0; k < 2; ++k) { const float* gp = gpost + k * 512 + lane * 8; const f32x4 ga = *(const f32x4*)gp, gb = *(const f32x4*)(gp + 4);
 #pragma unroll
                     for (int e = 0; e < 4; ++e) { x[k * 8 + e] += mv[k * 8 + e] * rs * ga[e]; x[k * 8 + 4 + e] += mv[k * 8 + 4 + e] * rs * gb[e]; }
-                    float* xo = xout + (size_t)row * DM + k * 512 + lane * 8;
-                    *(f32x4*)xo = (f32x4){x[k * 8 + 0], x[k * 8 + 1], x[k * 8 + 2], x[k * 8 + 3]}; *(f32x4*)(xo + 4) = (f32x4){x[k * 8 + 4], x[k * 8 + 5], x[k * 8 + 6], x[k * 8 + 7]}; }
+                    if (xout_f32) { float* xo = xout + (size_t)row * DM + k * 512 + lane * 8;
+                        *(f32x4*)xo = (f32x4){x[k * 8 + 0], x[k * 8 + 1], x[k * 8 + 2], x[k * 8 + 3]}; *(f32x4*)(xo + 4) = (f32x4){x[k * 8 + 4], x[k * 8 + 5], x[k * 8 + 6], x[k * 8 + 7]}; }
+                    else { u32x4 wx; wx.x = cvt_pk_bf16(x[k * 8 + 0], x[k * 8 + 1]); wx.y = cvt_pk_bf16(x[k * 8 + 2], x[k * 8 + 3]); wx.z = cvt_pk_bf16(x[k * 8 + 4], x[k * 8 + 5]); wx.w = cvt_pk_bf16(x[k * 8 + 6], x[k * 8 + 7]);
+                        *(u32x4*)(xout16 + (size_t)row * DM + k * 512 + lane * 8) = wx;
+                        x[k * 8 + 0] = bf_lo(wx.x); x[k * 8 + 1] = bf_hi(wx.x); x[k * 8 + 2] = bf_lo(wx.y); x[k * 8 + 3] = bf_hi(wx.y); x[k * 8 + 4] = bf_lo(wx.z); x[k * 8 + 5] = bf_hi(wx.z); x[k * 8 + 6] = bf_lo(wx.w); x[k * 8 + 7] = bf_hi(wx.w); } }
             }
             if (gpre) {
                 float ss = 0.f;
@@ -602,7 +618,7 @@
     P0 = __builtin_amdgcn_mfma_f32_32x32x16_bf16(kf_[0], qf[0], negm, 0, 0, 0); \
     _Pragma("unroll") for (int d0 = 1; d0 < 4; ++d0) P0 = __builtin_amdgcn_mfma_f32_32x32x16_bf16(kf_[d0], qf[d0], P0, 0, 0, 0); \
     __builtin_amdgcn_sched_barrier(0); \
-    _Pragma("unroll") for (int d0 = 0; d0 < 4; ++d0) kf_[d0] = *(LAS const bf16x8*)((KB) + 4096 + ko[d0]); \
+    _Pragma("unroll") for (int d0 = 0; d0 < 4; ++d0) kf_[d0] = *(LAS const bf16x8*)((KB) + 8192 + ko[d0]); \
     __builtin_amdgcn_sched_barrier(0); \
     P1 = __builtin_amdgcn_mfma_f32_32x32x16_bf16(kf_[0], qf[0], negm, 0, 0, 0); \
     _Pragma("unroll") for (int d0 = 1; d0 < 4; ++d0) P1 = __builtin_amdgcn_mfma_f32_32x32x16_bf16(kf_[d0], qf[d0], P1, 0, 0, 0); \
@@ -621,30 +637,30 @@
         w0_.x = cvt_pk_bf16(P0[q * 8 + 0], P0[q * 8 + 1]); w0_.y = cvt_pk_bf16(P0[q * 8 + 2], P0[q * 8 + 3]); w0_.z = cvt_pk_bf16(P0[q * 8 + 4], P0[q * 8 + 5]); w0_.w = cvt_pk_bf16(P0[q * 8 + 6], P0[q * 8 + 7]); \
         w1_.x = cvt_pk_bf16(P1[q * 8 + 0], P1[q * 8 + 1]); w1_.y = cvt_pk_bf16(P1[q * 8 + 2], P1[q * 8 + 3]); w1_.z = cvt_pk_bf16(P1[q * 8 + 4], P1[q * 8 + 5]); w1_.w = cvt_pk_bf16(P1[q * 8 + 6], P1[q * 8 + 7]); \
         PB[q] = __builtin_bit_cast(bf16x8, w0_); PB[2 + q] = __builtin_bit_cast(bf16x8, w1_); } } while (0)
-__device__ void attn_phase(const Ctx& c, const bf16_t* Q, const bf16_t* Kg, const bf16_t* Vt, bf16_t* OB, const float* biasT) {
-    constexpr int KSUB = 8192, VSUB = 16384, STAGE = 49152, VS_OFF = 16384, BT_OFF = 98304;
+__device__ void attn_phase(const Ctx& c, const bf16_t* Q, const bf16_t* Kg, const bf16_t* Vt, bf16_t* ON, const float* biasT, const float* scal, const float* hn) {
+    constexpr int SUB = 16384, STAGE = 32768, V_OFF = 65536, BT_OFF = 131072 + 128;
     LAS unsigned char* lds = c.lds;
     LAS unsigned char* ldsr = lds; asm volatile("" : "+s"(ldsr) :: "memory");
     for (int itu = 0; ; ++itu) {
         const int L = itu * c.G + c.vc; if (L >= 2048) break;
-        const int tid = opaque_tid(), lane = tid & 63, wid = __builtin_amdgcn_readfirstlane(tid >> 6), l31 = lane & 31, hi = lane >> 5;
-        const int i7 = 7 - (L >> 8), trip = (L & 255) >> 2, j4 = L & 3;
-        const int qb = (i7 & 1) ? (8 * (i7 >> 1) + 7 - j4) : (8 * (i7 >> 1) + j4);
-        const int b = trip >> 4, h = (trip >> 1) & 7, br = trip & 1, q0 = qb * 256, NI = 2 * qb + 2;
+        const int tid = opaque_tid(), lane = tid & 63, wid = __builtin_amdgcn_readfirstlane(tid >> 6), br = wid >> 2, wq = wid & 3, l31 = lane & 31, hi = lane >> 5;
         const int prow = (l31 & ~12) | ((l31 & 4) << 1) | ((l31 & 8) >> 1);
-        const int kbase = prow * 128, krx = (prow >> 1) & 7;
-        const int vbase = VS_OFF + l31 * 128, vx0 = hi ^ ((l31 >> 1) & 7);
+        const int kbase = prow * 256, kx0 = (br * 8 + hi) ^ (prow & 15);
+        const int vbase = V_OFF + l31 * 128, vx0 = hi ^ ((l31 >> 1) & 7);
         int ko[4], vo[4];
 #pragma unroll
-        for (int q = 0; q < 4; ++q) { ko[q] = (((q << 1) | hi) ^ krx) << 4; vo[q] = (vx0 ^ (q << 1)) << 4; }
-        const int kr0 = 8 * wid + (lane >> 3), kc = (lane & 7) ^ ((kr0 >> 1) & 7);
+        for (int q = 0; q < 4; ++q) { ko[q] = (kx0 ^ (q << 1)) << 4; vo[q] = (vx0 ^ (q << 1)) << 4; }
+        const int kr0 = 4 * wid + (lane >> 4), kc = (lane & 15) ^ (kr0 & 15);
         const int vr0 = 8 * wid + (lane >> 3), vcx = (lane & 7) ^ ((vr0 >> 1) & 7);
         const int dst0 = wid * 1024, dst1 = (wid + 8) * 1024;
         LAS const float* btab = (LAS const float*)(lds + BT_OFF);
+        const int i7 = 7 - (L >> 8), pair = (L & 255) >> 3, jj8 = L & 7;
+        const int qb = (i7 & 1) ? (16 * (i7 >> 1) + 15 - jj8) : (16 * (i7 >> 1) + jj8);
+        const int b = pair >> 3, h = pair & 7, q0 = qb * 128, NI = qb + 1;
         const size_t tokb = (size_t)b * SEQ;
-        const bf16_t* kg = Kg + (tokb + kr0) * DM + h * 128 + br * 64 + kc * 8;
+        const bf16_t* kg = Kg + (tokb + kr0) * DM + h * 128 + kc * 8;
         const bf16_t* vg = Vt + ((size_t)((b * 8 + h) * 128) << 13) + vr0 * 64 + vcx * 8;
-        const bf16_t* qp = Q + (tokb + q0 + wid * 32 + l31) * DM + h * 128 + br * 64 + hi * 8;
+        const bf16_t* qp = Q + (tokb + q0 + wq * 32 + l31) * DM + h * 128 + br * 64 + hi * 8;
         bf16x8 qf[4];
 #pragma unroll
         for (int d0 = 0; d0 < 4; ++d0) qf[d0] = *(const bf16x8*)(qp + d0 * 16);
@@ -652,29 +668,29 @@
         if (tid == 128) ((LAS float*)(lds + BT_OFF))[0] = -1e30f;
 #pragma unroll
         for (int sb = 0; sb < 2; ++sb) {
-            ATTN_DMA(kg + (size_t)sb * 64 * DM, sb * KSUB + dst0);
-            ATTN_DMA(vg + (size_t)sb * 8192, VS_OFF + sb * VSUB + dst0); ATTN_DMA(vg + (size_t)sb * 8192 + 4096, VS_OFF + sb * VSUB + dst1);
+            ATTN_DMA(kg + (size_t)sb * 64 * DM, sb * SUB + dst0); ATTN_DMA(kg + (size_t)(sb * 64 + 32) * DM, sb * SUB + dst1);
+            ATTN_DMA(vg + (size_t)sb * 8192, V_OFF + sb * SUB + dst0); ATTN_DMA(vg + (size_t)sb * 8192 + 4096, V_OFF + sb * SUB + dst1);
         }
         f32x16 o[4], negm;
 #pragma unroll
         for (int r = 0; r < 16; ++r) { o[0][r] = 0.f; o[1][r] = 0.f; o[2][r] = 0.f; o[3][r] = 0.f; negm[r] = 0.f; }
         float lrun = 0.f;
-        const int qrow = q0 + wid * 32 + l31;
+        const int qrow = q0 + wq * 32 + l31;
         for (int it = 0; it < NI; ++it) {
             const int st = it & 1, kt0 = it * 128;
             asm volatile("s_waitcnt vmcnt(0) lgkmcnt(0)\n\ts_barrier" ::: "memory");
             if (it + 1 < NI) { const int s2 = (st ^ 1) * STAGE;
 #pragma unroll
                 for (int sb = 0; sb < 2; ++sb) { const bf16_t* kn = kg + (size_t)(kt0 + 128 + sb * 64) * DM; const bf16_t* vn = vg + (size_t)((it + 1) * 2 + sb) * 8192;
-                    ATTN_DMA(kn, s2 + sb * KSUB + dst0);
-                    ATTN_DMA(vn, s2 + VS_OFF + sb * VSUB + dst0); ATTN_DMA(vn + 4096, s2 + VS_OFF + sb * VSUB + dst1); } }
+                    ATTN_DMA(kn, s2 + sb * SUB + dst0); ATTN_DMA(kn + 32 * DM, s2 + sb * SUB + dst1);
+                    ATTN_DMA(vn, V_OFF + s2 + sb * SUB + dst0); ATTN_DMA(vn + 4096, V_OFF + s2 + sb * SUB + dst1); } }
             LAS const unsigned char* kbp = ldsr + st * STAGE + kbase;
             LAS const unsigned char* vbp = ldsr + st * STAGE + vbase;
 #pragma unroll
             for (int sb = 0; sb < 2; ++sb) {
                 f32x16 pa0, pa1;
-                ATTN_QK(pa0, pa1, kbp + sb * KSUB);
-                if (it >= NI - 3) { const int dd = qrow - kt0 - sb * 64 - 8 * hi; ATTN_BAND(pa0, pa1, dd); }
+                ATTN_QK(pa0, pa1, kbp + sb * SUB);
+                if (it >= NI - 2) { const int dd = qrow - kt0 - sb * 64 - 8 * hi; ATTN_BAND(pa0, pa1, dd); }
                 float mxa = max3f(pa0[0], pa0[1], pa1[0]), mxb = max3f(pa0[2], pa0[3], pa1[1]); mxa = max3f(mxa, pa1[2], pa1[3]);
 #pragma unroll
                 for (int r = 4; r < 16; r += 4) { mxa = max3f(mxa, pa0[r], pa0[r + 1]); mxb = max3f(mxb, pa0[r + 2], pa0[r + 3]); mxa = max3f(mxa, pa1[r], pa1[r + 1]); mxb = max3f(mxb, pa1[r + 2], pa1[r + 3]); }
@@ -689,18 +705,36 @@
                 }
                 bf16x8 pk[4];
                 ATTN_EXP(pa0, pa1, pk);
-                ATTN_PV(pk, vbp + sb * VSUB);
+                ATTN_PV(pk, vbp + sb * SUB);
             }
         }
-        {
-            const int te = opaque_tid(), le31 = te & 31, hie = (te & 63) >> 5, wide = __builtin_amdgcn_readfirstlane(te >> 6);
-            const float inv = frcp(lrun + __shfl_xor(lrun, 32));
-            bf16_t* op = OB + (size_t)br * TOK * DM + ((size_t)b * SEQ + q0 + wide * 32 + le31) * DM + h * 128;
+        __syncthreads();
+        const int te = opaque_tid(), le31 = te & 31, hie = (te & 63) >> 5, wide = __builtin_amdgcn_readfirstlane(te >> 6), wqe = wide & 3;
+        const float lam = scal[0], onem = scal[1];
+        float inv = frcp(lrun + __shfl_xor(lrun, 32));
+        if (wide >= 4) inv *= lam;
+        LAS float* comb = (LAS float*)lds;
+        if (wide >= 4) {
 #pragma unroll
             for (int blk = 0; blk < 4; ++blk)
 #pragma unroll
-                for (int r4 = 0; r4 < 4; ++r4) { const int dv = blk * 32 + 8 * r4 + 4 * hie;
-                    u32x2 w; w.x = cvt_pk_bf16(o[blk][r4 * 4 + 0] * inv, o[blk][r4 * 4 + 1] * inv); w.y = cvt_pk_bf16(o[blk][r4 * 4 + 2] * inv, o[blk][r4 * 4 + 3] * inv);
+                for (int r = 0; r < 16; ++r) comb[(wqe * 128 + blk * 32 + (r & 3) + 8 * (r >> 2) + 4 * hie) * 32 + le31] = o[blk][r] * inv;
+        }
+        __syncthreads();
+        if (wide < 4) {
+            float ss = 0.f;
+#pragma unroll
+            for (int blk = 0; blk < 4; ++blk)
+#pragma unroll
+                for (int r = 0; r < 16; ++r) { const float v = o[blk][r] * inv - comb[(wqe * 128 + blk * 32 + (r & 3) + 8 * (r >> 2) + 4 * hie) * 32 + le31]; o[blk][r] = v; ss += v * v; }
+            ss += __shfl_xor(ss, 32);
+            const float rs = rsqrtf(ss * (1.0f / 128.0f) + EPS) * onem;
+            bf16_t* op = ON + ((size_t)b * SEQ + q0 + wqe * 32 + le31) * DM + h * 128;
+#pragma unroll
+            for (int blk = 0; blk < 4; ++blk)
+#pragma unroll
+                for (int r4 = 0; r4 < 4; ++r4) { const int dv = blk * 32 + 8 * r4 + 4 * hie; const f32x4 g4 = *(const f32x4*)(hn + dv);
+                    u32x2 w; w.x = cvt_pk_bf16(o[blk][r4 * 4 + 0] * rs * g4[0], o[blk][r4 * 4 + 1] * rs * g4[1]); w.y = cvt_pk_bf16(o[blk][r4 * 4 + 2] * rs * g4[2], o[blk][r4 * 4 + 3] * rs * g4[3]);
                     *(u32x2*)(op + dv) = w; }
         }
         __syncthreads();
@@ -711,36 +745,6 @@
 #undef ATTN_BAND
 #undef ATTN_EXP
 #undef ATTN_DMA
-
-__device__ void attn_combine(const Ctx& c, const bf16_t* OB, bf16_t* ON, const float* scal, const float* hn) {
-    const int tid_ = opaque_tid(), lane = tid_ & 63, wid_ = __builtin_amdgcn_readfirstlane(tid_ >> 6);
-    const float lam = scal[0], onem = scal[1];
-    for (int r0 = (wid_ * c.G + c.bx) * 4; r0 < TOK; r0 += 8 * c.G * 4) {
-        u32x4 a[4][2], bb[4][2];
-#pragma unroll
-        for (int rr = 0; rr < 4; ++rr)
-#pragma unroll
-            for (int k = 0; k < 2; ++k) { const size_t off = (size_t)(r0 + rr) * DM + k * 512 + lane * 8; a[rr][k] = *(const u32x4*)(OB + off); bb[rr][k] = *(const u32x4*)(OB + (size_t)TOK * DM + off); }
-#pragma unroll
-        for (int rr = 0; rr < 4; ++rr)
-#pragma unroll
-            for (int k = 0; k < 2; ++k) {
-                const u32x4 x1 = a[rr][k], x2 = bb[rr][k];
-                float v[8];
-                v[0] = bf_lo(x1.x) - lam * bf_lo(x2.x); v[1] = bf_hi(x1.x) - lam * bf_hi(x2.x); v[2] = bf_lo(x1.y) - lam * bf_lo(x2.y); v[3] = bf_hi(x1.y) - lam * bf_hi(x2.y);
-                v[4] = bf_lo(x1.z) - lam * bf_lo(x2.z); v[5] = bf_hi(x1.z) - lam * bf_hi(x2.z); v[6] = bf_lo(x1.w) - lam * bf_lo(x2.w); v[7] = bf_hi(x1.w) - lam * bf_hi(x2.w);
-                float ss = 0.f;
-#pragma unroll
-                for (int e = 0; e < 8; ++e) ss += v[e] * v[e];
-                ss += __shfl_xor(ss, 1); ss += __shfl_xor(ss, 2); ss += __shfl_xor(ss, 4); ss += __shfl_xor(ss, 8);
-                const float rs = rsqrtf(ss * (1.0f / 128.0f) + EPS) * onem;
-                const int dv = (lane & 15) * 8; const f32x4 g0 = *(const f32x4*)(hn + dv), g1 = *(const f32x4*)(hn + dv + 4);
-                u32x4 w; w.x = cvt_pk_bf16(v[0] * rs * g0[0], v[1] * rs * g0[1]); w.y = cvt_pk_bf16(v[2] * rs * g0[2], v[3] * rs * g0[3]);
-                w.z = cvt_pk_bf16(v[4] * rs * g1[0], v[5] * rs * g1[1]); w.w = cvt_pk_bf16(v[6] * rs * g1[2], v[7] * rs * g1[3]);
-                *(u32x4*)(ON + (size_t)(r0 + rr) * DM + k * 512 + lane * 8) = w;
-            }
-    }
-}
 
 __global__ void __launch_bounds__(512, 2) yoco_fwd(Params p) {
     extern __shared__ __attribute__((aligned(16))) unsigned char lds_raw[];
@@ -757,13 +761,13 @@
     bf16_t* Qb = (bf16_t*)(ws + WS_Q); bf16_t* ONb = (bf16_t*)(ws + WS_ON); bf16_t* HKV = (bf16_t*)(ws + WS_HKV);
     bf16_t* Kb = (bf16_t*)(ws + WS_K); bf16_t* Vtb = (bf16_t*)(ws + WS_VT);
 
-    enum { K_PRO = 0, K_WIN = 1, K_Z = 2, K_SCAN = 3, K_Y = 4, K_GLU = 5, K_NORMA = 6, K_UP = 7, K_DOWN = 8, K_NORMB = 9, K_K = 10, K_VT = 11, K_Q = 12, K_ATTN = 13, K_O = 14, K_ACOMB = 15 };
-    for (int ph = 0; ph < 37; ++ph) {
+    enum { K_PRO = 0, K_WIN = 1, K_Z = 2, K_SCAN = 3, K_Y = 4, K_GLU = 5, K_NORMA = 6, K_UP = 7, K_DOWN = 8, K_NORMB = 9, K_K = 10, K_VT = 11, K_Q = 12, K_ATTN = 13, K_O = 14 };
+    for (int ph = 0; ph < 35; ++ph) {
         int kind, layer;
         if (ph == 0) { kind = K_PRO; layer = 0; }
         else if (ph < 19) { layer = (ph - 1) / 9; kind = 1 + (ph - 1) % 9; }
-        else { int k; if (ph < 29) { layer = 2; k = ph - 19; } else { layer = 3; k = ph - 27; }
-            kind = k < 3 ? K_K + k : (k == 3 ? K_ATTN : (k == 4 ? K_ACOMB : (k == 5 ? K_O : K_NORMA + (k - 6)))); }
+        else { int k; if (ph < 28) { layer = 2; k = ph - 19; } else { layer = 3; k = ph - 26; }
+            kind = k < 3 ? K_K + k : (k == 3 ? K_ATTN : (k == 4 ? K_O : K_NORMA + (k - 5))); }
         const int j = layer & 1;
         if (kind == K_SCAN) continue;
         for (int rep = 0; rep < (((REPEAT_MASK >> kind) & 1) ? 2 : 1); ++rep) {
@@ -797,26 +801,24 @@
                 convert_weights(c, p);
 #endif
             }
-            const float* xin = X; float* xout = X; const bf16_t* mix = HM; const float* gpost; const float* gpre; const float* gkv = nullptr;
-            if (kind == K_PRO) { xin = p.in[0]; xout = nullptr; mix = nullptr; gpost = nullptr; gpre = p.in[1]; }
-            else if (kind == K_NORMA) { if (layer == 0) xin = p.in[0]; gpost = p.in[2] + layer * DM; gpre = p.in[3] + layer * DM; }
-            else { gpost = p.in[4] + layer * DM; gpre = layer < 3 ? p.in[1] + (layer + 1) * DM : nullptr; if (layer == 1) gkv = p.in[17]; }
+            const void* xin = X; void* xout = X; int xin_f32 = 0, xout_f32 = 0; const bf16_t* mix = HM; const float* gpost; const float* gpre; const float* gkv = nullptr;
+            if (kind == K_PRO) { xin = p.in[0]; xin_f32 = 1; xout = nullptr; mix = nullptr; gpost = nullptr; gpre = p.in[1]; }
+            else if (kind == K_NORMA) { if (layer == 0) { xin = p.in[0]; xin_f32 = 1; } if (layer == 3) xout = Kb; gpost = p.in[2] + layer * DM; gpre = p.in[3] + layer * DM; }
+            else { gpost = p.in[4] + layer * DM; gpre = layer < 3 ? p.in[1] + (layer + 1) * DM : nullptr; if (layer == 1) gkv = p.in[17]; if (layer == 3) { xin = Kb; xout_f32 = 1; } }
 #ifndef NO_NORM
-            norm_phase(c, xin, xout, mix, gpost, gpre, HM, gkv, HKV);
+            norm_phase(c, xin, xin_f32, xout, xout_f32, mix, gpost, gpre, HM, gkv, HKV);
 #endif
         } else if (kind == K_SCAN) {
 #ifndef NO_SCAN
             scan_phase(c, p, j);
 #endif
-        } else if (kind == K_ACOMB) {
-            attn_combine(c, (const bf16_t*)(ws + WS_OB), ONb, (const float*)(ws + WS_SCAL) + j * 4, p.in[24] + j * 128);
         } else {
 #ifndef NO_ATTN
-            attn_phase(c, Qb, Kb, Vtb, (bf16_t*)(ws + WS_OB), (const float*)(ws + WS_BIAS));
+            attn_phase(c, Qb, Kb, Vtb, ONb, (const float*)(ws + WS_BIAS), (const float*)(ws + WS_SCAL) + j * 4, p.in[24] + j * 128);
 #endif
         }
         }
-        if (!(kind == K_K || kind == K_VT || ph == 36)) { if (ph == 0) grid.sync(); else { XcdBarrier xb_; xb_.bar = (unsigned*)(ws + WS_BAR); xb_.x = xb_xcc_id(); xb_.st = (volatile LAS unsigned*)(c.lds + 131072); xcd_barrier(xb_); } }
+        if (!(kind == K_K || kind == K_VT || ph == 34)) { if (ph == 0) grid.sync(); else { XcdBarrier xb_; xb_.bar = (unsigned*)(ws + WS_BAR); xb_.x = xb_xcc_id(); xb_.st = (volatile LAS unsigned*)(c.lds + 131072); xcd_barrier(xb_); } }
     }
 }
 
```
